# Kernel optimization log

Measured on AMD Instinct MI355X. Metric: run time of the kernel, lower is better.

## Reference

```python
"""Hybrid bidirectional encoder trunk: DEPTH layers, each with two parallel token mixers
(windowed GQA with sink logits, differential attention) merged by per-channel sigmoid
gates, followed by a gated MLP with a centred depthwise convolution.

Inputs:  x (BATCH, SEQ, D_MODEL) float32 plus per-layer parameters stacked on a leading
         DEPTH axis and one T5 relative-position bias table (N_BUCKETS, HA + HB) shared by
         all layers.
Output:  (BATCH, SEQ, D_MODEL)
"""
import math
import jax, jax.numpy as jnp
from jax import lax
import numpy as np

D_MODEL = 1024
BATCH = 8
SEQ = 2048
DEPTH = 4

HEAD_DIM = 64
HA = 8
KV_A = 2
G_A = HA // KV_A
HB = 4
WA = HA * HEAD_DIM
WB = HB * 2 * HEAD_DIM
WINDOW = 128
BLK = 128
QBLK = 128
N_BUCKETS = 32
MAX_DIST = 128
D_FF = 2816
CONV_WIDTH = 3
EPS = 1e-6
QA_W, KA_W, VA_W = WA, KV_A * HEAD_DIM, KV_A * HEAD_DIM
QB_W, KB_W, VB_W = HB * 2 * HEAD_DIM, HB * 2 * HEAD_DIM, HB * 2 * HEAD_DIM
IN_W = QA_W + KA_W + VA_W + QB_W + KB_W + VB_W


def rms_norm(x, g):
    xf = x.astype(jnp.float32)
    y = xf * lax.rsqrt(jnp.mean(xf * xf, axis=-1, keepdims=True) + EPS)
    return (y * g.astype(jnp.float32)).astype(x.dtype)


def t5_bucket(rel):
    """Bidirectional T5 bucket of relative position rel = key_pos - query_pos (int32)."""
    half = N_BUCKETS // 2
    max_exact = half // 2
    ret = jnp.where(rel > 0, half, 0)
    n = jnp.abs(rel)
    nf = jnp.maximum(n, 1).astype(jnp.float32)
    large = max_exact + (jnp.log(nf / max_exact) / math.log(MAX_DIST / max_exact)
                         * (half - max_exact)).astype(jnp.int32)
    large = jnp.minimum(large, half - 1)
    return ret + jnp.where(n < max_exact, n, large)


def windowed_gqa(q, k, v, sink, bias_tab):
    """q (B,S,HA,hd), k/v (B,S,KV_A,hd), sink (HA,), bias_tab (N_BUCKETS,HA) -> (B,S,WA)."""
    B, S = q.shape[0], q.shape[1]
    nb = S // BLK
    qb = q.reshape(B, nb, BLK, KV_A, G_A, HEAD_DIM)

    def band(t):
        tp = jnp.pad(t, ((0, 0), (BLK, BLK), (0, 0), (0, 0))).reshape(B, nb + 2, BLK, KV_A, HEAD_DIM)
        return jnp.concatenate([tp[:, :-2], tp[:, 1:-1], tp[:, 2:]], axis=2)

    kw, vw = band(k), band(v)
    s = jnp.einsum('bnqkgd,bnskd->bnkgqs', qb, kw).astype(jnp.float32) * (HEAD_DIM ** -0.5)
    rel = jnp.arange(3 * BLK)[None, :] - BLK - jnp.arange(BLK)[:, None]
    kpos = (jnp.arange(nb)[:, None] - 1) * BLK + jnp.arange(3 * BLK)[None, :]
    valid = (jnp.abs(rel) <= WINDOW)[None] & ((kpos >= 0) & (kpos < S))[:, None, :]
    bias = bias_tab[t5_bucket(rel)].astype(jnp.float32).transpose(2, 0, 1)
    s = s + bias.reshape(KV_A, G_A, BLK, 3 * BLK)
    s = jnp.where(valid[None, :, None, None], s, -jnp.inf)
    sink_col = jnp.broadcast_to(sink.astype(jnp.float32).reshape(1, 1, KV_A, G_A, 1, 1),
                                s.shape[:-1] + (1,))
    p = jax.nn.softmax(jnp.concatenate([s, sink_col], axis=-1), axis=-1)[..., :-1]
    o = jnp.einsum('bnkgqs,bnskd->bnqkgd', p.astype(v.dtype), vw)
    return o.reshape(B, S, WA)


def diff_attention(q, k, v, lam, lam_init, subln_g, bias_tab):
    """q/k (B,S,HB,2,hd), v (B,S,HB,2hd), lam scalar, bias_tab (N_BUCKETS,HB) -> (B,S,WB)."""
    B, S = q.shape[0], q.shape[1]
    nb = S // QBLK
    qblocks = q.reshape(B, nb, QBLK, HB, 2, HEAD_DIM).transpose(1, 0, 2, 3, 4, 5)
    kpos = jnp.arange(S)

    def one_block(args):
        qb, i = args
        qpos = i * QBLK + jnp.arange(QBLK)
        bias = bias_tab[t5_bucket(kpos[None, :] - qpos[:, None])].astype(jnp.float32)
        bias = bias.transpose(2, 0, 1)
        s = jnp.einsum('bqhcd,bkhcd->bhcqk', qb, k).astype(jnp.float32) * (HEAD_DIM ** -0.5)
        p = jax.nn.softmax(s + bias[None, :, None], axis=-1)
        a = p[:, :, 0] - lam * p[:, :, 1]
        return jnp.einsum('bhqk,bkhe->bqhe', a.astype(v.dtype), v)

    o = lax.map(one_block, (qblocks, jnp.arange(nb)))
    o = o.transpose(1, 0, 2, 3, 4).reshape(B, S, HB, 2 * HEAD_DIM)
    o = rms_norm(o, subln_g) * (1.0 - lam_init)
    return o.reshape(B, S, WB)


def dwconv_centred(u, w, b):
    """u (B,S,C), w (CONV_WIDTH,C), b (C,): centred depthwise conv over positions."""
    S = u.shape[1]
    pad = CONV_WIDTH // 2
    up = jnp.pad(u, ((0, 0), (pad, pad), (0, 0)))
    out = b
    for j in range(CONV_WIDTH):
        out = out + up[:, j:j + S] * w[j]
    return out


def setup_inputs(seed: int = 0) -> dict:
    key = jax.random.key(seed)
    ks = jax.random.split(key, 24)
    f32 = jnp.float32
    nrm = lambda k, shape, s: jax.random.normal(k, shape, f32) * s
    L, D = DEPTH, D_MODEL
    return {
        "x": nrm(ks[0], (BATCH, SEQ, D), 1.0),
        "ln1_g": 1.0 + nrm(ks[1], (L, D), 0.02),
        "w_in": nrm(ks[2], (L, D, IN_W), D ** -0.5),
        "qn_a": 1.0 + nrm(ks[3], (L, HEAD_DIM), 0.02),
        "kn_a": 1.0 + nrm(ks[4], (L, HEAD_DIM), 0.02),
        "sink": nrm(ks[5], (L, HA), 0.5),
        "qn_b": 1.0 + nrm(ks[6], (L, HEAD_DIM), 0.02),
        "kn_b": 1.0 + nrm(ks[7], (L, HEAD_DIM), 0.02),
        "lam_q1": nrm(ks[8], (L, HEAD_DIM), 0.1),
        "lam_k1": nrm(ks[9], (L, HEAD_DIM), 0.1),
        "lam_q2": nrm(ks[10], (L, HEAD_DIM), 0.1),
        "lam_k2": nrm(ks[11], (L, HEAD_DIM), 0.1),
        "subln_g": 1.0 + nrm(ks[12], (L, 2 * HEAD_DIM), 0.02),
        "rel_bias": nrm(ks[13], (N_BUCKETS, HA + HB), 0.5),
        "w_gate": nrm(ks[14], (L, D, 2 * D), D ** -0.5),
        "b_gate": nrm(ks[15], (L, 2 * D), 0.02),
        "w_a_proj": nrm(ks[16], (L, WA, D), WA ** -0.5),
        "w_b_proj": nrm(ks[17], (L, WB, D), WB ** -0.5),
        "w_o": nrm(ks[18], (L, D, D), D ** -0.5),
        "ln2_g": 1.0 + nrm(ks[19], (L, D), 0.02),
        "w_up": nrm(ks[20], (L, D, 2 * D_FF), D ** -0.5),
        "conv_w": nrm(ks[21], (L, CONV_WIDTH, 2 * D_FF), CONV_WIDTH ** -0.5),
        "conv_b": nrm(ks[22], (L, 2 * D_FF), 0.02),
        "w_down": nrm(ks[23], (L, D_FF, D), D_FF ** -0.5),
    }


def reference(x, ln1_g, w_in, qn_a, kn_a, sink, qn_b, kn_b, lam_q1, lam_k1, lam_q2, lam_k2,
              subln_g, rel_bias, w_gate, b_gate, w_a_proj, w_b_proj, w_o, ln2_g, w_up,
              conv_w, conv_b, w_down):
    B, S, D = x.shape
    bias_a, bias_b = rel_bias[:, :HA], rel_bias[:, HA:]
    cuts = np.cumsum([QA_W, KA_W, VA_W, QB_W, KB_W]).tolist()
    for l in range(DEPTH):
        h = rms_norm(x, ln1_g[l])
        z = h @ w_in[l]
        zqa, zka, zva, zqb, zkb, zvb = jnp.split(z, cuts, axis=-1)
        q_a = rms_norm(zqa.reshape(B, S, HA, HEAD_DIM), qn_a[l])
        k_a = rms_norm(zka.reshape(B, S, KV_A, HEAD_DIM), kn_a[l])
        v_a = zva.reshape(B, S, KV_A, HEAD_DIM)
        o_a = windowed_gqa(q_a, k_a, v_a, sink[l], bias_a)
        q_b = rms_norm(zqb.reshape(B, S, HB, 2, HEAD_DIM), qn_b[l])
        k_b = rms_norm(zkb.reshape(B, S, HB, 2, HEAD_DIM), kn_b[l])
        v_b = zvb.reshape(B, S, HB, 2 * HEAD_DIM)
        lam_init = 0.8 - 0.6 * math.exp(-0.3 * l)
        lam = (jnp.exp(jnp.sum(lam_q1[l].astype(jnp.float32) * lam_k1[l].astype(jnp.float32)))
               - jnp.exp(jnp.sum(lam_q2[l].astype(jnp.float32) * lam_k2[l].astype(jnp.float32)))
               + lam_init)
        o_b = diff_attention(q_b, k_b, v_b, lam, lam_init, subln_g[l], bias_b)
        gates = jax.nn.sigmoid(h @ w_gate[l] + b_gate[l])
        g_a, g_b = gates[..., :D], gates[..., D:]
        mix = g_a * (o_a @ w_a_proj[l]) + g_b * (o_b @ w_b_proj[l])
        x = x + mix @ w_o[l]
        h2 = rms_norm(x, ln2_g[l])
        u = dwconv_centred(h2 @ w_up[l], conv_w[l], conv_b[l])
        val, gate = u[..., :D_FF], u[..., D_FF:]
        x = x + (jax.nn.silu(gate) * val) @ w_down[l]
    return x
```

## Files before the change

kernel.hip:

```cpp
#include <hip/hip_runtime.h>
#include <cstdio>
#include <cstdint>
#include <cmath>

namespace nv {
typedef unsigned short bf16;
constexpr int D = 1024, B = 8, S = 2048, T = B * S, L = 4;
constexpr int HA = 8, KVA = 2, HB = 4, HD = 64;
constexpr int INW = 2304, GW = 2048, ZG = INW + GW;
constexpr int FF = 2816, FF2 = 2 * FF;
constexpr int C_QA = 0, C_KA = 512, C_VA = 640, C_QB = 768, C_KB = 1280, C_VB = 1792, C_G = 2304;
constexpr float EPS = 1e-6f;
constexpr float LOG2E = 1.4426950408889634f;
constexpr float C2 = 0.125f * LOG2E;

__device__ __forceinline__ float bf2f(bf16 v) { return __uint_as_float(((unsigned)v) << 16); }
__device__ __forceinline__ bf16 f2bf(float f) { unsigned u = __float_as_uint(f); return (bf16)((u + 0x7fffu + ((u >> 16) & 1u)) >> 16); }
__device__ __forceinline__ float ldf(const float* p) { return *p; }
__device__ __forceinline__ float ldf(const bf16* p) { return bf2f(*p); }

__device__ __forceinline__ int t5_bucket(int rel) {
    const int n = rel < 0 ? -rel : rel; int v;
    if (n < 8) v = n; else if (n < 12) v = 8; else if (n < 16) v = 9; else if (n < 23) v = 10; else if (n < 32) v = 11;
    else if (n < 46) v = 12; else if (n < 64) v = 13; else if (n < 91) v = 14; else v = 15;
    return (rel > 0 ? 16 : 0) + v;
}
__device__ __forceinline__ float ss16(const float* ss, int t) { const float4* p = (const float4*)(ss + (size_t)t * 16); const float4 a = p[0], b = p[1], c = p[2], d = p[3];
    return ((a.x + a.y) + (a.z + a.w)) + ((b.x + b.y) + (b.z + b.w)) + ((c.x + c.y) + (c.z + c.w)) + ((d.x + d.y) + (d.z + d.w)); }
__device__ __forceinline__ void ss16_store(float* ss, int t, float s, int lane) { if (lane < 16) ss[(size_t)t * 16 + lane] = lane == 0 ? s : 0.f; }
__device__ __forceinline__ float wave_sum(float v) {
#pragma unroll
    for (int o = 1; o < 64; o <<= 1) v += __shfl_xor(v, o);
    return v;
}
__device__ __forceinline__ float wave_max(float v) {
#pragma unroll
    for (int o = 1; o < 64; o <<= 1) v = fmaxf(v, __shfl_xor(v, o));
    return v;
}

template <typename TA>
__global__ void __launch_bounds__(256) n_gemm(const TA* __restrict__ A, int lda, const float* __restrict__ gk, const float* __restrict__ W, int ldw, float* __restrict__ C, int ldc, int K) {
    __shared__ float As[16][68];
    __shared__ float Ws[16][64];
    const int tid = threadIdx.x, tx = tid & 15, ty = tid >> 4;
    const int m0 = blockIdx.y * 64, n0 = blockIdx.x * 64;
    float acc[4][4];
#pragma unroll
    for (int i = 0; i < 4; ++i)
#pragma unroll
        for (int j = 0; j < 4; ++j) acc[i][j] = 0.f;
    for (int k0 = 0; k0 < K; k0 += 16) {
#pragma unroll
        for (int i = 0; i < 4; ++i) { const int e = tid + i * 256, r = e >> 4, c = e & 15; float v = ldf(A + (size_t)(m0 + r) * lda + k0 + c); if (gk) v *= gk[k0 + c]; As[c][r] = v; }
#pragma unroll
        for (int i = 0; i < 4; ++i) { const int e = tid + i * 256, r = e >> 6, c = e & 63; Ws[r][c] = W[(size_t)(k0 + r) * ldw + n0 + c]; }
        __syncthreads();
#pragma unroll
        for (int kk = 0; kk < 16; ++kk) {
            float a[4], b[4];
#pragma unroll
            for (int i = 0; i < 4; ++i) { a[i] = As[kk][ty * 4 + i]; b[i] = Ws[kk][tx * 4 + i]; }
#pragma unroll
            for (int i = 0; i < 4; ++i)
#pragma unroll
                for (int j = 0; j < 4; ++j) acc[i][j] += a[i] * b[j];
        }
        __syncthreads();
    }
#pragma unroll
    for (int i = 0; i < 4; ++i)
#pragma unroll
        for (int j = 0; j < 4; ++j) C[(size_t)(m0 + ty * 4 + i) * ldc + n0 + tx * 4 + j] = acc[i][j];
}

__global__ void __launch_bounds__(256) n_init_x(const float* __restrict__ x, float* __restrict__ xf, bf16* __restrict__ xb, float* __restrict__ ss) {
    const int row = blockIdx.x * 4 + (threadIdx.x >> 6), lane = threadIdx.x & 63;
    float s = 0.f;
    for (int c = lane; c < D; c += 64) { const float v = x[(size_t)row * D + c]; xf[(size_t)row * D + c] = v; xb[(size_t)row * D + c] = f2bf(v); s += v * v; }
    s = wave_sum(s);
    ss16_store(ss, row, s, lane);
}

__global__ void __launch_bounds__(256) n_post_in(const float* __restrict__ Z, const float* __restrict__ ss, const float* __restrict__ qn_a, const float* __restrict__ kn_a,
                                                 const float* __restrict__ qn_b, const float* __restrict__ kn_b, bf16* __restrict__ zg, int row0) {
    const int r = blockIdx.x, t = row0 + r, wave = threadIdx.x >> 6, lane = threadIdx.x & 63;
    const float rs = rsqrtf(ss16(ss, t) * (1.0f / D) + EPS);
    for (int g = wave; g < INW / 64; g += 4) {
        float v = Z[(size_t)r * INW + g * 64 + lane] * rs;
        const float* gain = nullptr; float sc = 1.f;
        if (g < 8) { gain = qn_a; sc = C2; } else if (g < 10) { gain = kn_a; } else if (g < 12) { } else if (g < 20) { gain = qn_b; sc = C2; } else if (g < 28) { gain = kn_b; }
        if (gain) { const float q = wave_sum(v * v); v = v * rsqrtf(q * (1.0f / 64.0f) + EPS) * gain[lane] * sc; }
        zg[(size_t)t * ZG + g * 64 + lane] = f2bf(v);
    }
}
__global__ void __launch_bounds__(256) n_post_gate(const float* __restrict__ G, const float* __restrict__ ss, const float* __restrict__ bg, bf16* __restrict__ zg, int row0) {
    const int r = blockIdx.x, t = row0 + r;
    const float rs = rsqrtf(ss16(ss, t) * (1.0f / D) + EPS);
    for (int c = threadIdx.x; c < GW; c += 256) { const float v = G[(size_t)r * GW + c] * rs + bg[c]; zg[(size_t)t * ZG + C_G + c] = f2bf(1.0f / (1.0f + __expf(-v))); }
}

__global__ void __launch_bounds__(64) n_attn_a(bf16* __restrict__ zg, const float* __restrict__ sink, const float* __restrict__ rel_bias) {
    __shared__ float qs[64]; __shared__ float ps[5 * 64];
    const int t = blockIdx.x, h = blockIdx.y, lane = threadIdx.x, b = t / S, s = t % S, kv = h >> 2;
    qs[lane] = bf2f(zg[(size_t)t * ZG + C_QA + h * 64 + lane]);
    __syncthreads();
    const int j0 = s - 128;
    float sc[5]; float m = sink[h] * LOG2E;
#pragma unroll
    for (int i = 0; i < 5; ++i) {
        const int jj = i * 64 + lane, j = j0 + jj; float v = -1e30f;
        if (jj <= 256 && j >= 0 && j < S) {
            const bf16* kp = zg + (size_t)(b * S + j) * ZG + C_KA + kv * 64; float d = 0.f;
            for (int e = 0; e < 64; ++e) d += qs[e] * bf2f(kp[e]);
            v = d + rel_bias[t5_bucket(j - s) * 12 + h] * LOG2E;
        }
        sc[i] = v; m = fmaxf(m, v);
    }
    m = wave_max(m);
    float l = 0.f;
#pragma unroll
    for (int i = 0; i < 5; ++i) { const float p = (sc[i] > -1e29f) ? exp2f(sc[i] - m) : 0.f; ps[i * 64 + lane] = p; l += p; }
    l = wave_sum(l) + exp2f(sink[h] * LOG2E - m);
    __syncthreads();
    float o = 0.f;
    for (int jj = 0; jj <= 256; ++jj) { const int j = j0 + jj; if (j >= 0 && j < S) o += ps[jj] * bf2f(zg[(size_t)(b * S + j) * ZG + C_VA + kv * 64 + lane]); }
    zg[(size_t)t * ZG + C_QA + h * 64 + lane] = f2bf(o / l);
}

__global__ void __launch_bounds__(256) n_attn_b(bf16* __restrict__ zg, const float* __restrict__ rel_bias, const float* __restrict__ lq1, const float* __restrict__ lk1,
                                               const float* __restrict__ lq2, const float* __restrict__ lk2, const float* __restrict__ subg, float lam_init) {
    __shared__ float qs[128]; __shared__ float av[S]; __shared__ float s1s[S]; __shared__ float red[8]; __shared__ float osum[256];
    const int t = blockIdx.x, h = blockIdx.y, tid = threadIdx.x, lane = tid & 63, wave = tid >> 6, b = t / S, s = t % S;
    if (tid < 128) qs[tid] = bf2f(zg[(size_t)t * ZG + C_QB + h * 128 + tid]);
    float d1 = wave_sum(lq1[lane] * lk1[lane]), d2 = wave_sum(lq2[lane] * lk2[lane]);
    const float lam = __expf(d1) - __expf(d2) + lam_init;
    __syncthreads();
    float m0 = -1e30f, m1 = -1e30f;
#pragma unroll 1
    for (int i = 0; i < 8; ++i) {
        const int j = i * 256 + tid; const bf16* kp = zg + (size_t)(b * S + j) * ZG + C_KB + h * 128; float a0 = 0.f, a1 = 0.f;
#pragma unroll 8
        for (int e = 0; e < 64; ++e) { a0 += qs[e] * bf2f(kp[e]); a1 += qs[64 + e] * bf2f(kp[64 + e]); }
        const float bi = rel_bias[t5_bucket(j - s) * 12 + 8 + h] * LOG2E;
        a0 += bi; a1 += bi; av[j] = a0; s1s[j] = a1; m0 = fmaxf(m0, a0); m1 = fmaxf(m1, a1);
    }
    m0 = wave_max(m0); m1 = wave_max(m1);
    if (lane == 0) { red[wave] = m0; red[4 + wave] = m1; }
    __syncthreads();
    m0 = fmaxf(fmaxf(red[0], red[1]), fmaxf(red[2], red[3])); m1 = fmaxf(fmaxf(red[4], red[5]), fmaxf(red[6], red[7]));
    __syncthreads();
    float l0 = 0.f, l1 = 0.f;
#pragma unroll 1
    for (int i = 0; i < 8; ++i) { const int j = i * 256 + tid; const float p0 = exp2f(av[j] - m0), p1 = exp2f(s1s[j] - m1); av[j] = p0; s1s[j] = p1; l0 += p0; l1 += p1; }
    l0 = wave_sum(l0); l1 = wave_sum(l1);
    if (lane == 0) { red[wave] = l0; red[4 + wave] = l1; }
    __syncthreads();
    l0 = (red[0] + red[1]) + (red[2] + red[3]); l1 = (red[4] + red[5]) + (red[6] + red[7]);
#pragma unroll 1
    for (int i = 0; i < 8; ++i) { const int j = i * 256 + tid; av[j] = av[j] / l0 - lam * (s1s[j] / l1); }
    __syncthreads();
    const int e = tid & 127, half = tid >> 7; float o = 0.f;
    for (int j = half * 1024; j < half * 1024 + 1024; ++j) o += av[j] * bf2f(zg[(size_t)(b * S + j) * ZG + C_VB + h * 128 + e]);
    osum[tid] = o;
    __syncthreads();
    float ov = 0.f, q = 0.f;
    if (tid < 128) { ov = osum[tid] + osum[tid + 128]; q = ov * ov; }
    q = wave_sum(q);
    __syncthreads();
    if (lane == 0) red[wave] = q;
    __syncthreads();
    const float qq = red[0] + red[1];
    if (tid < 128) zg[(size_t)t * ZG + C_QB + h * 128 + tid] = f2bf(ov * rsqrtf(qq * (1.0f / 128.0f) + EPS) * subg[tid] * (1.0f - lam_init));
}

__global__ void __launch_bounds__(256) n_post_mix(const float* __restrict__ PA, const float* __restrict__ PB, const bf16* __restrict__ zg, bf16* __restrict__ mix, int row0) {
    const int r = blockIdx.x, t = row0 + r;
    for (int c = threadIdx.x; c < D; c += 256) {
        const float ga = bf2f(zg[(size_t)t * ZG + C_G + c]), gb = bf2f(zg[(size_t)t * ZG + C_G + D + c]);
        mix[(size_t)t * D + c] = f2bf(ga * PA[(size_t)r * D + c] + gb * PB[(size_t)r * D + c]);
    }
}
__global__ void __launch_bounds__(256) n_post_res(const float* __restrict__ tmp, float* __restrict__ xf, bf16* __restrict__ xb, float* __restrict__ ss_out, int row0) {
    __shared__ float red[4];
    const int r = blockIdx.x, t = row0 + r, lane = threadIdx.x & 63, wave = threadIdx.x >> 6; float s = 0.f;
    for (int c = threadIdx.x; c < D; c += 256) { const float v = xf[(size_t)t * D + c] + tmp[(size_t)r * D + c]; xf[(size_t)t * D + c] = v; xb[(size_t)t * D + c] = f2bf(v); s += v * v; }
    s = wave_sum(s); if (lane == 0) red[wave] = s;
    __syncthreads();
    if (ss_out) ss16_store(ss_out, t, (red[0] + red[1]) + (red[2] + red[3]), threadIdx.x);
}
constexpr int HW = FF / 2;
__global__ void __launch_bounds__(256) n_post_conv(const float* __restrict__ U, const float* __restrict__ ss, const float* __restrict__ cw, const float* __restrict__ cb, bf16* __restrict__ a, int row0, int j0) {
    const int r = blockIdx.x, t = row0 + r;
    const float rs1 = rsqrtf(ss16(ss, t) * (1.0f / D) + EPS);
    const float rs0 = r > 0 ? rsqrtf(ss16(ss, t - 1) * (1.0f / D) + EPS) : 0.f;
    const float rs2 = r < S - 1 ? rsqrtf(ss16(ss, t + 1) * (1.0f / D) + EPS) : 0.f;
    for (int j = threadIdx.x; j < HW; j += 256) {
        float u[2];
#pragma unroll
        for (int gsel = 0; gsel < 2; ++gsel) {
            const int col = gsel * FF + j0 + j, uc = gsel * HW + j;
            const float y1 = U[(size_t)r * (2 * HW) + uc] * rs1;
            const float y0 = r > 0 ? U[(size_t)(r - 1) * (2 * HW) + uc] * rs0 : 0.f;
            const float y2 = r < S - 1 ? U[(size_t)(r + 1) * (2 * HW) + uc] * rs2 : 0.f;
            u[gsel] = cb[col] + cw[col] * y0 + cw[FF2 + col] * y1 + cw[2 * FF2 + col] * y2;
        }
        const float sg = u[1] / (1.0f + __expf(-u[1]));
        a[(size_t)t * FF + j0 + j] = f2bf(sg * u[0]);
    }
}
__global__ void __launch_bounds__(256) n_rowss(const float* __restrict__ xf, float* __restrict__ ss_out) {
    const int row = blockIdx.x * 4 + (threadIdx.x >> 6), lane = threadIdx.x & 63; float s = 0.f;
    for (int c = lane; c < D; c += 64) { const float v = xf[(size_t)row * D + c]; s += v * v; }
    s = wave_sum(s); ss16_store(ss_out, row, s, lane);
}
}


namespace pg8 {
using namespace nv;
#define PG8_LAS __attribute__((address_space(3)))
typedef unsigned short bf16_t;
typedef short bf16x8 __attribute__((ext_vector_type(8)));
typedef float f32x4 __attribute__((ext_vector_type(4)));
typedef unsigned u32x4 __attribute__((ext_vector_type(4)));
typedef unsigned u32x2 __attribute__((ext_vector_type(2)));
constexpr int BM = 256, BK = 64, HALF = 128, HTB = HALF * BK * 2  , STAGE_BYTES = 8 * HTB, NXCD = 8, WGM = 8;
constexpr int XOFF = 131072 + 1024;

__host__ __device__ __forceinline__ int lds_byte(int r, int c) { const int st = (r >> 4) * 2 + (c >> 5), rr = r & 15, cc = c & 31, ob = rr * 64 + cc * 2; return st * 1024 + (ob ^ (((ob >> 9) & 1) << 5)); }
__host__ __device__ __forceinline__ void stage_rc(int b, int& R, int& C) { const int st = b / 1024, sb = b % 1024, swz = sb ^ (((sb >> 9) & 1) << 5); R = (st >> 1) * 16 + swz / 64; C = (st & 1) * 32 + (swz % 64) / 2; }
__host__ __device__ __forceinline__ int perm32(int rho) { const int n = rho >> 4, i = rho & 15; return 8 * (i >> 2) + 4 * n + (i & 3); }

struct Unit { int pm, pn, z; };
typedef float f32x2 __attribute__((ext_vector_type(2))); typedef __bf16 bf16x2_t __attribute__((ext_vector_type(2)));
__device__ __forceinline__ unsigned cvt_pk_bf16(float lo, float hi) { f32x2 v = {lo, hi}; bf16x2_t b = __builtin_convertvector(v, bf16x2_t); return __builtin_bit_cast(unsigned, b); }
__device__ __forceinline__ float bflo(unsigned w) { return __uint_as_float(w << 16); }
__device__ __forceinline__ float bfhi(unsigned w) { return __uint_as_float(w & 0xffff0000u); }

struct SchedStd {
    int nM, nN, nwg, G, c; const char* A; const char* Bt; size_t at, bt;
    __device__ void init(const void* A_, int lda, const void* Bt_, int K, int M, int N, int G_, int c_) { nM = M / BM; nN = N / BM; nwg = nM * nN; G = G_; c = c_; A = (const char*)A_; Bt = (const char*)Bt_; at = (size_t)BM * lda * 2; bt = (size_t)BM * K * 2; }
    __device__ bool next(int i, Unit& u) const {
        const long L = (long)i * G + c; if (L >= nwg) return false;
        int wgid = (int)L; { const int q = nwg / NXCD, r = nwg % NXCD, xcd = wgid % NXCD, off = wgid / NXCD; wgid = (xcd < r ? xcd * (q + 1) : r * (q + 1) + (xcd - r) * q) + off; }
        const int nig = WGM * nN, gid = wgid / nig, fm = gid * WGM, gsz = (nM - fm) < WGM ? (nM - fm) : WGM;
        u.pm = fm + ((wgid % nig) % gsz); u.pn = (wgid % nig) / gsz; u.z = 0; return true;
    }
    __device__ __forceinline__ const char* aptr(const Unit& u) const { return A + (size_t)u.pm * at; }
    __device__ __forceinline__ const char* bptr(const Unit& u) const { return Bt + (size_t)u.pn * bt; }
    __device__ __forceinline__ void a_ready(const Unit&) const {}
    __device__ __forceinline__ void done(const Unit&) const {}
};
struct SchedMix {
    SchedStd b; const char* A1; const char* Bt1;
    __device__ bool next(int i, Unit& u) const { if (!b.next(i >> 1, u)) return false; u.z = i & 1; return true; }
    __device__ __forceinline__ const char* aptr(const Unit& u) const { return (u.z ? A1 : b.A) + (size_t)u.pm * b.at; }
    __device__ __forceinline__ const char* bptr(const Unit& u) const { return (u.z ? Bt1 : b.Bt) + (size_t)u.pn * b.bt; }
    __device__ __forceinline__ void a_ready(const Unit&) const {}
    __device__ __forceinline__ void done(const Unit&) const {}
};
struct SchedDown {
    SchedStd b; const float* yb; const float* cw; const float* cb; bf16_t* a;
    __device__ bool next(int i, Unit& u) const { return b.next(i, u); }
    __device__ __forceinline__ const char* aptr(const Unit& u) const { return b.aptr(u); }
    __device__ __forceinline__ const char* bptr(const Unit& u) const { return b.bptr(u); }
    __device__ __forceinline__ void a_ready(const Unit& u) const {
        const int pm = u.pm;
        if (yb)
        for (int idx = threadIdx.x; idx < 2 * FF; idx += 512) {
            const int which = idx >= FF ? 1 : 0, j = idx - which * FF;
            float uv[2];
#pragma unroll
            for (int gs = 0; gs < 2; ++gs) {
                const int col = gs * FF + j; float y0, y1, y2;
                if (which == 0) { y0 = (pm & 7) ? yb[((size_t)(pm - 1) * 4 + 3) * FF2 + col] : 0.f; y1 = yb[((size_t)pm * 4 + 0) * FF2 + col]; y2 = yb[((size_t)pm * 4 + 1) * FF2 + col]; }
                else { y0 = yb[((size_t)pm * 4 + 2) * FF2 + col]; y1 = yb[((size_t)pm * 4 + 3) * FF2 + col]; y2 = ((pm & 7) != 7) ? yb[((size_t)(pm + 1) * 4 + 0) * FF2 + col] : 0.f; }
                uv[gs] = cb[col] + cw[col] * y0 + cw[FF2 + col] * y1 + cw[2 * FF2 + col] * y2;
            }
            const float sg = uv[1] * __builtin_amdgcn_rcpf(1.0f + __builtin_amdgcn_exp2f(-uv[1] * LOG2E));
            a[(size_t)(pm * BM + which * 255) * FF + j] = f2bf(sg * uv[0]);
        }
        asm volatile("s_waitcnt vmcnt(0)" ::: "memory");
        __builtin_amdgcn_s_barrier();
        asm volatile("" ::: "memory");
    }
    __device__ __forceinline__ void done(const Unit&) const {}
};

struct EpiIn {
    static constexpr bool PERM = true, AFTER_DRAIN = false;
    __device__ static constexpr bool zero_after(const Unit&) { return true; }
    bf16_t* zg; const float* ss; const float *qn_a, *kn_a, *qn_b, *kn_b, *bg;
    __device__ __forceinline__ void operator()(f32x4 (&acc)[2][2][4][2], const Unit& u, int wr, int wc, int fr, int fq, PG8_LAS unsigned char*) const {
        const int g = u.pn * 4 + wc, colb = u.pn * BM + wc * 64 + 8 * fq;
        const float* gain = nullptr; float sc = 1.f; int mode = 0;
        if (g < 8) { gain = qn_a; sc = C2; mode = 1; } else if (g < 10) { gain = kn_a; mode = 1; } else if (g < 12) { mode = 0; } else if (g < 20) { gain = qn_b; sc = C2; mode = 1; }
        else if (g < 28) { gain = kn_b; mode = 1; } else if (g < 36) { mode = 0; } else { mode = 2; }
        f32x4 gv[2][2];
#pragma unroll
        for (int bj = 0; bj < 2; ++bj)
#pragma unroll
            for (int n = 0; n < 2; ++n) {
                if (mode == 1) gv[bj][n] = *(const f32x4*)(gain + 32 * bj + 8 * fq + 4 * n) * sc;
                else if (mode == 2) gv[bj][n] = *(const f32x4*)(bg + (colb - C_G) + 32 * bj + 4 * n);
                else gv[bj][n] = (f32x4){1.f, 1.f, 1.f, 1.f};
            }
#pragma unroll
        for (int ai = 0; ai < 2; ++ai)
#pragma unroll
            for (int m = 0; m < 4; ++m) {
                const int row = u.pm * BM + ai * HALF + wr * 64 + m * 16 + fr;
                const float rs = rsqrtf(ss16(ss, row) * (1.0f / D) + EPS);
                f32x4 v[2][2];
#pragma unroll
                for (int bj = 0; bj < 2; ++bj)
#pragma unroll
                    for (int n = 0; n < 2; ++n) v[bj][n] = acc[ai][bj][m][n] * rs;
                if (mode == 1) {
                    float q = 0.f;
#pragma unroll
                    for (int bj = 0; bj < 2; ++bj)
#pragma unroll
                        for (int n = 0; n < 2; ++n) { const f32x4 x = v[bj][n]; q += (x[0] * x[0] + x[1] * x[1]) + (x[2] * x[2] + x[3] * x[3]); }
                    q += __shfl_xor(q, 16); q += __shfl_xor(q, 32);
                    const float r2 = rsqrtf(q * (1.0f / 64.0f) + EPS);
#pragma unroll
                    for (int bj = 0; bj < 2; ++bj)
#pragma unroll
                        for (int n = 0; n < 2; ++n) v[bj][n] = v[bj][n] * r2 * gv[bj][n];
                } else if (mode == 2) {
#pragma unroll
                    for (int bj = 0; bj < 2; ++bj)
#pragma unroll
                        for (int n = 0; n < 2; ++n) { f32x4 x = v[bj][n] + gv[bj][n];
#pragma unroll
                            for (int e = 0; e < 4; ++e) x[e] = __builtin_amdgcn_rcpf(1.0f + __builtin_amdgcn_exp2f(-x[e] * LOG2E));
                            v[bj][n] = x; }
                }
                bf16_t* rowp = zg + (size_t)row * ZG + colb;
#pragma unroll
                for (int bj = 0; bj < 2; ++bj) { u32x4 w; w.x = cvt_pk_bf16(v[bj][0][0], v[bj][0][1]); w.y = cvt_pk_bf16(v[bj][0][2], v[bj][0][3]); w.z = cvt_pk_bf16(v[bj][1][0], v[bj][1][1]); w.w = cvt_pk_bf16(v[bj][1][2], v[bj][1][3]);
                    *(u32x4*)(rowp + 32 * bj) = w; }
            }
    }
};
struct EpiMix {
    static constexpr bool PERM = true, AFTER_DRAIN = false;
    __device__ static bool zero_after(const Unit& u) { return u.z != 0; }
    const bf16_t* zg; bf16_t* mix;
    __device__ __forceinline__ void operator()(f32x4 (&acc)[2][2][4][2], const Unit& u, int wr, int wc, int fr, int fq, PG8_LAS unsigned char*) const {
        const int col0 = u.pn * BM + wc * 32 + 8 * fq;
#pragma unroll
        for (int ai = 0; ai < 2; ++ai)
#pragma unroll
            for (int m = 0; m < 4; ++m) {
                const int row = u.pm * BM + ai * HALF + wr * 64 + m * 16 + fr;
#pragma unroll
                for (int bj = 0; bj < 2; ++bj) {
                    const int col = col0 + bj * HALF;
                    const u32x4 gb = *(const u32x4*)(zg + (size_t)row * ZG + C_G + D + col);
                    if (u.z == 0) {
                        const u32x4 ga = *(const u32x4*)(zg + (size_t)row * ZG + C_G + col);
                        f32x4 r0, r1;
                        r0[0] = bflo(ga.x) * __builtin_amdgcn_rcpf(bflo(gb.x)); r0[1] = bfhi(ga.x) * __builtin_amdgcn_rcpf(bfhi(gb.x)); r0[2] = bflo(ga.y) * __builtin_amdgcn_rcpf(bflo(gb.y)); r0[3] = bfhi(ga.y) * __builtin_amdgcn_rcpf(bfhi(gb.y));
                        r1[0] = bflo(ga.z) * __builtin_amdgcn_rcpf(bflo(gb.z)); r1[1] = bfhi(ga.z) * __builtin_amdgcn_rcpf(bfhi(gb.z)); r1[2] = bflo(ga.w) * __builtin_amdgcn_rcpf(bflo(gb.w)); r1[3] = bfhi(ga.w) * __builtin_amdgcn_rcpf(bfhi(gb.w));
                        acc[ai][bj][m][0] *= r0; acc[ai][bj][m][1] *= r1;
                    } else {
                        const f32x4 v0 = acc[ai][bj][m][0] * (f32x4){bflo(gb.x), bfhi(gb.x), bflo(gb.y), bfhi(gb.y)}, v1 = acc[ai][bj][m][1] * (f32x4){bflo(gb.z), bfhi(gb.z), bflo(gb.w), bfhi(gb.w)};
                        u32x4 w; w.x = cvt_pk_bf16(v0[0], v0[1]); w.y = cvt_pk_bf16(v0[2], v0[3]); w.z = cvt_pk_bf16(v1[0], v1[1]); w.w = cvt_pk_bf16(v1[2], v1[3]);
                        *(u32x4*)(mix + (size_t)row * D + col) = w;
                    }
                }
            }
    }
};
struct EpiRes {
    static constexpr bool PERM = false, AFTER_DRAIN = false;
    __device__ static constexpr bool zero_after(const Unit&) { return true; }
    const float* base; float* xf; bf16_t* xb; float* ssn;
    __device__ __forceinline__ void operator()(f32x4 (&acc)[2][2][4][2], const Unit& u, int wr, int wc, int fr, int fq, PG8_LAS unsigned char*) const {
        const int col0 = u.pn * BM + wc * 32 + 4 * fq;
#pragma unroll
        for (int ai = 0; ai < 2; ++ai)
#pragma unroll
            for (int m = 0; m < 4; ++m) {
                const int row = u.pm * BM + ai * HALF + wr * 64 + m * 16 + fr; const size_t off = (size_t)row * D + col0; float q = 0.f;
#pragma unroll
                for (int bj = 0; bj < 2; ++bj)
#pragma unroll
                    for (int n = 0; n < 2; ++n) { const f32x4 bs = *(const f32x4*)(base + off + bj * HALF + n * 16); const f32x4 o = bs + acc[ai][bj][m][n];
                        *(f32x4*)(xf + off + bj * HALF + n * 16) = o; q += (o[0] * o[0] + o[1] * o[1]) + (o[2] * o[2] + o[3] * o[3]);
                        if (xb) { u32x2 w; w.x = cvt_pk_bf16(o[0], o[1]); w.y = cvt_pk_bf16(o[2], o[3]); *(u32x2*)(xb + off + bj * HALF + n * 16) = w; } }
                if (ssn) { q += __shfl_xor(q, 16); q += __shfl_xor(q, 32); if (fq == 0) ssn[(size_t)row * 16 + u.pn * 4 + wc] = q; }
                if (m & 1) asm volatile("" ::: "memory");
            }
    }
};
#define DPPF(oldv, src, ctrl, bc) __int_as_float(__builtin_amdgcn_update_dpp(__float_as_int(oldv), __float_as_int(src), (ctrl), 0xF, 0xF, (bc)))
struct EpiUp {
    static constexpr bool PERM = true, AFTER_DRAIN = false;
    __device__ static constexpr bool zero_after(const Unit&) { return true; }
    bf16_t* a; const float* ss; const float* cw; const float* cb; float* yb;
    __device__ __forceinline__ void operator()(f32x4 (&acc)[2][2][4][2], const Unit& u, int wr, int wc, int fr, int fq, PG8_LAS unsigned char* lds) const {
        const int wid = wr * 4 + wc;
        PG8_LAS float* X = (PG8_LAS float*)(lds + XOFF);
#pragma unroll
        for (int ai = 0; ai < 2; ++ai)
#pragma unroll
            for (int m = 0; m < 4; ++m) {
                const int row = u.pm * BM + ai * HALF + wr * 64 + m * 16 + fr;
                const float rs = rsqrtf(ss16(ss, row) * (1.0f / D) + EPS);
#pragma unroll
                for (int bj = 0; bj < 2; ++bj)
#pragma unroll
                    for (int n = 0; n < 2; ++n) acc[ai][bj][m][n] *= rs;
            }
#pragma unroll
        for (int ai = 0; ai < 2; ++ai) {
            if (fr == 0) {
#pragma unroll
                for (int bj = 0; bj < 2; ++bj)
#pragma unroll
                    for (int n = 0; n < 2; ++n) *(PG8_LAS f32x4*)(X + ((wid * 2 + ai) * 2 + 0) * 64 + 32 * bj + 8 * fq + 4 * n) = acc[ai][bj][0][n];
            }
            if (fr == 15) {
#pragma unroll
                for (int bj = 0; bj < 2; ++bj)
#pragma unroll
                    for (int n = 0; n < 2; ++n) *(PG8_LAS f32x4*)(X + ((wid * 2 + ai) * 2 + 1) * 64 + 32 * bj + 8 * fq + 4 * n) = acc[ai][bj][3][n];
            }
        }
        {
            const int ccol = u.pn * 128 + wc * 32 + 8 * fq;
            if (wr == 0 && fr < 2) {
#pragma unroll
                for (int bj = 0; bj < 2; ++bj)
#pragma unroll
                    for (int n = 0; n < 2; ++n) *(f32x4*)(yb + ((size_t)u.pm * 4 + fr) * FF2 + bj * FF + ccol + 4 * n) = acc[0][bj][0][n];
            }
            if (wr == 1 && fr >= 14) {
#pragma unroll
                for (int bj = 0; bj < 2; ++bj)
#pragma unroll
                    for (int n = 0; n < 2; ++n) *(f32x4*)(yb + ((size_t)u.pm * 4 + 2 + (fr - 14)) * FF2 + bj * FF + ccol + 4 * n) = acc[1][bj][3][n];
            }
        }
        asm volatile("s_waitcnt lgkmcnt(0)" ::: "memory"); __builtin_amdgcn_s_barrier(); asm volatile("" ::: "memory");
#pragma unroll
        for (int n = 0; n < 2; ++n) {
            const int ccol = u.pn * 128 + wc * 32 + 8 * fq + 4 * n;
            f32x4 w0[2], w1[2], w2[2], bb[2];
#pragma unroll
            for (int bj = 0; bj < 2; ++bj) { w0[bj] = *(const f32x4*)(cw + bj * FF + ccol); w1[bj] = *(const f32x4*)(cw + FF2 + bj * FF + ccol); w2[bj] = *(const f32x4*)(cw + 2 * FF2 + bj * FF + ccol); bb[bj] = *(const f32x4*)(cb + bj * FF + ccol); }
#pragma unroll
            for (int ai = 0; ai < 2; ++ai) {
                const int pw = wr ? wid - 4 : wid + 4, pai = wr ? ai : 0;
                const int nw = wr ? wid - 4 : wid + 4, nai = wr ? 1 : ai;
                f32x4 xp[2], xn[2];
#pragma unroll
                for (int bj = 0; bj < 2; ++bj) { xp[bj] = *(PG8_LAS f32x4*)(X + ((pw * 2 + pai) * 2 + 1) * 64 + 32 * bj + 8 * fq + 4 * n); xn[bj] = *(PG8_LAS f32x4*)(X + ((nw * 2 + nai) * 2 + 0) * 64 + 32 * bj + 8 * fq + 4 * n); }
#pragma unroll
                for (int m = 0; m < 4; ++m) {
                    const int trow = ai * HALF + wr * 64 + m * 16 + fr;
                    float uv[2][4];
#pragma unroll
                    for (int bj = 0; bj < 2; ++bj)
#pragma unroll
                        for (int e = 0; e < 4; ++e) {
                            const float cur = acc[ai][bj][m][n][e];
                            float rp, rn;
                            if (m > 0) rp = DPPF(0.f, acc[ai][bj][m > 0 ? m - 1 : 0][n][e], 0x121, true); else rp = xp[bj][e];
                            if (m < 3) rn = DPPF(0.f, acc[ai][bj][m < 3 ? m + 1 : 3][n][e], 0x12F, true); else rn = xn[bj][e];
                            const float prev = DPPF(rp, cur, 0x111, false), next = DPPF(rn, cur, 0x101, false);
                            uv[bj][e] = bb[bj][e] + w0[bj][e] * prev + w1[bj][e] * cur + w2[bj][e] * next;
                        }
                    f32x4 o;
#pragma unroll
                    for (int e = 0; e < 4; ++e) o[e] = uv[0][e] * uv[1][e] * __builtin_amdgcn_rcpf(1.0f + __builtin_amdgcn_exp2f(-uv[1][e] * LOG2E));
                    u32x2 w; w.x = cvt_pk_bf16(o[0], o[1]); w.y = cvt_pk_bf16(o[2], o[3]);
                    if (trow != 0 && trow != 255) *(u32x2*)(a + (size_t)(u.pm * BM + trow) * FF + ccol) = w;
                    asm volatile("" ::: "memory");
                }
            }
        }
    }
};

template <class Epi, class Sched, bool ALIGN_EPI = false, bool SP2 = false>
__device__ __forceinline__ void gemm_phase(PG8_LAS unsigned char* lds, const int K, const int lda, const Sched& S, const Epi& E) {
    int tid_ = threadIdx.x; asm volatile("" : "+v"(tid_));
    const int tid = tid_, wid = __builtin_amdgcn_readfirstlane(tid >> 6), lane = tid & 63, wr = wid >> 2, wc = wid & 3, fr = lane & 15, fq = lane >> 4;
    const int nt = K / BK;
    unsigned voffA[2], voffB[2];
#pragma unroll
    for (int i = 0; i < 2; ++i) { int R, C; stage_rc(tid * 16 + i * 8192, R, C); const int Rb = Epi::PERM ? ((R & ~31) + perm32(R & 31)) : R;
        voffA[i] = (unsigned)(R * lda + C) * 2u; voffB[i] = (unsigned)(Rb * K + C) * 2u; }
    const size_t kstep = (size_t)(BK * 2);
    const size_t hstepB = (size_t)HALF * K * 2;
    const size_t hstepA = (size_t)HALF * lda * 2;
    const unsigned ldsw = (unsigned)wid * 1024u;
    const int aoff = lds_byte(wr * 64 + fr, fq * 8), boff = lds_byte(wc * 32 + fr, fq * 8);
#define PG8_SA(b, h) (((b) * 2 + (h)) * HTB)
#define PG8_SB(b, h) ((4 + (b) * 2 + (h)) * HTB)
#define PG8_STAGE(bufoff, gbase, voff) do { _Pragma("unroll") for (int _i = 0; _i < 2; ++_i) \
        __builtin_amdgcn_global_load_lds((const unsigned*)((const char*)(gbase) + (voff)[_i]), (PG8_LAS unsigned*)(lds + (bufoff) + ldsw + _i * 8192), 16, 0, 0); } while (0)
#define PG8_LDA(dst, b, h) do { _Pragma("unroll") for (int m = 0; m < 4; ++m) _Pragma("unroll") for (int k = 0; k < 2; ++k) dst[m][k] = *(const PG8_LAS bf16x8*)(lds + PG8_SA(b, h) + aoff + m * 2048 + k * 1024); } while (0)
#define PG8_LDB(dst, b, h) do { _Pragma("unroll") for (int n = 0; n < 2; ++n) _Pragma("unroll") for (int k = 0; k < 2; ++k) dst[n][k] = *(const PG8_LAS bf16x8*)(lds + PG8_SB(b, h) + boff + n * 2048 + k * 1024); } while (0)
#define PG8_MMA(ai, bj, At, Bt) do { __builtin_amdgcn_s_setprio(1); _Pragma("unroll") for (int m = 0; m < 4; ++m) _Pragma("unroll") for (int n = 0; n < 2; ++n) _Pragma("unroll") for (int k = 0; k < 2; ++k) \
        acc[ai][bj][m][n] = __builtin_amdgcn_mfma_f32_16x16x32_bf16(Bt[n][k], At[m][k], acc[ai][bj][m][n], 0, 0, 0); __builtin_amdgcn_s_setprio(0); } while (0)
#define PG8_WAIT_V(n) asm volatile("s_waitcnt vmcnt(" #n ")" ::: "memory")
#define PG8_WAIT_L(n) asm volatile("s_waitcnt lgkmcnt(" #n ")" ::: "memory")
#define PG8_BAR __builtin_amdgcn_s_barrier()
#define PG8_SCHED __builtin_amdgcn_sched_barrier(0)
    Unit cur, nxt; int ui = 0;
    if (!S.next(0, cur)) return;
    f32x4 acc[2][2][4][2];
#pragma unroll
    for (int a = 0; a < 2; ++a)
#pragma unroll
        for (int b = 0; b < 2; ++b)
#pragma unroll
            for (int m = 0; m < 4; ++m)
#pragma unroll
                for (int n = 0; n < 2; ++n) acc[a][b][m][n] = (f32x4){0.f, 0.f, 0.f, 0.f};
    bf16x8 At[4][2], B0[2][2], B1[2][2];
    const char* cA = S.aptr(cur); const char* cB = S.bptr(cur);
    S.a_ready(cur);
    if constexpr (SP2) {
        PG8_STAGE(PG8_SB(0, 0), cB, voffB); PG8_STAGE(PG8_SB(0, 1), cB + hstepB, voffB); PG8_STAGE(PG8_SA(0, 0), cA, voffA); PG8_STAGE(PG8_SA(0, 1), cA + hstepA, voffA);
        if (wr == 1) PG8_BAR;
        PG8_WAIT_V(2); PG8_BAR;
        PG8_STAGE(PG8_SB(1, 0), cB + kstep, voffB); PG8_STAGE(PG8_SA(1, 0), cA + kstep, voffA); PG8_STAGE(PG8_SB(1, 1), cB + hstepB + kstep, voffB);
        PG8_WAIT_V(6); PG8_BAR;
    } else {
        PG8_STAGE(PG8_SB(0, 0), cB, voffB); PG8_STAGE(PG8_SA(0, 0), cA, voffA); PG8_STAGE(PG8_SB(0, 1), cB + hstepB, voffB); PG8_STAGE(PG8_SA(0, 1), cA + hstepA, voffA);
        if (wr == 1) PG8_BAR;
        PG8_WAIT_V(4); PG8_BAR;
        PG8_STAGE(PG8_SB(1, 0), cB + kstep, voffB); PG8_STAGE(PG8_SA(1, 0), cA + kstep, voffA); PG8_STAGE(PG8_SB(1, 1), cB + hstepB + kstep, voffB);
        PG8_WAIT_V(6); PG8_BAR;
    }
    for (;;) {
        const bool has_next = S.next(ui + 1, nxt);
        const char* nA = has_next ? S.aptr(nxt) : cA; const char* nB = has_next ? S.bptr(nxt) : cB;
        for (int t = 0; t < nt; t += 2) {
            const bool last = (t == nt - 2);
            const char* a1 = cA + (size_t)(t + 1) * kstep;
            const char* a2 = last ? nA : cA + (size_t)(t + 2) * kstep; const char* b2 = last ? nB : cB + (size_t)(t + 2) * kstep;
            const char* a3 = a2 + kstep; const char* b3 = b2 + kstep;
            if (last && has_next) S.a_ready(nxt);
            if constexpr (SP2) {
            PG8_LDB(B0, 0, 0); PG8_LDB(B1, 0, 1); PG8_SCHED; PG8_LDA(At, 0, 0); PG8_STAGE(PG8_SA(1, 1), a1 + hstepA, voffA);
            PG8_WAIT_V(8); PG8_WAIT_L(0); PG8_BAR; PG8_MMA(0, 0, At, B0); PG8_MMA(0, 1, At, B1); PG8_BAR; PG8_SCHED;
            PG8_LDA(At, 0, 1); PG8_STAGE(PG8_SB(0, 0), b2, voffB); PG8_STAGE(PG8_SB(0, 1), b2 + hstepB, voffB); PG8_STAGE(PG8_SA(0, 0), a2, voffA);
            PG8_WAIT_V(8); PG8_WAIT_L(0); PG8_BAR; PG8_MMA(1, 0, At, B0); PG8_MMA(1, 1, At, B1); PG8_BAR; PG8_SCHED;
            PG8_LDB(B0, 1, 0); PG8_LDB(B1, 1, 1); PG8_SCHED; PG8_LDA(At, 1, 0); PG8_STAGE(PG8_SA(0, 1), a2 + hstepA, voffA);
            PG8_WAIT_V(8); PG8_WAIT_L(0); PG8_BAR; PG8_MMA(0, 0, At, B0); PG8_MMA(0, 1, At, B1); PG8_BAR; PG8_SCHED;
            PG8_LDA(At, 1, 1); PG8_STAGE(PG8_SB(1, 0), b3, voffB); PG8_STAGE(PG8_SB(1, 1), b3 + hstepB, voffB); PG8_STAGE(PG8_SA(1, 0), a3, voffA);
            PG8_WAIT_V(8); PG8_WAIT_L(0); PG8_BAR; PG8_MMA(1, 0, At, B0); PG8_MMA(1, 1, At, B1); PG8_BAR; PG8_SCHED;
            } else {
            PG8_LDB(B0, 0, 0); PG8_SCHED; PG8_LDA(At, 0, 0); PG8_STAGE(PG8_SA(1, 1), a1 + hstepA, voffA);
            PG8_WAIT_L(8); PG8_BAR; PG8_WAIT_L(0); PG8_MMA(0, 0, At, B0); PG8_BAR; PG8_SCHED;
            PG8_LDB(B1, 0, 1); PG8_STAGE(PG8_SB(0, 0), b2, voffB);
            PG8_BAR; PG8_WAIT_L(0); PG8_MMA(0, 1, At, B1); PG8_BAR;
            PG8_LDA(At, 0, 1); PG8_STAGE(PG8_SA(0, 0), a2, voffA);
            PG8_BAR; PG8_WAIT_L(0); PG8_MMA(1, 0, At, B0); PG8_BAR; PG8_SCHED;
            PG8_STAGE(PG8_SB(0, 1), b2 + hstepB, voffB);
            PG8_WAIT_V(6); PG8_BAR; PG8_MMA(1, 1, At, B1); PG8_BAR;
            PG8_LDB(B0, 1, 0); PG8_SCHED; PG8_LDA(At, 1, 0); PG8_STAGE(PG8_SA(0, 1), a2 + hstepA, voffA);
            PG8_WAIT_L(8); PG8_BAR; PG8_WAIT_L(0); PG8_MMA(0, 0, At, B0); PG8_BAR; PG8_SCHED;
            PG8_LDB(B1, 1, 1); PG8_STAGE(PG8_SB(1, 0), b3, voffB);
            PG8_BAR; PG8_WAIT_L(0); PG8_MMA(0, 1, At, B1); PG8_BAR;
            PG8_LDA(At, 1, 1); PG8_STAGE(PG8_SA(1, 0), a3, voffA);
            PG8_BAR; PG8_WAIT_L(0); PG8_MMA(1, 0, At, B0); PG8_BAR; PG8_SCHED;
            PG8_STAGE(PG8_SB(1, 1), b3 + hstepB, voffB);
            PG8_WAIT_V(6); PG8_BAR; PG8_MMA(1, 1, At, B1); PG8_BAR;
            }
        }
        if constexpr (ALIGN_EPI) { if (wr == 0) PG8_BAR; }
        if constexpr (!Epi::AFTER_DRAIN) { E(acc, cur, wr, wc, fr, fq, lds); S.done(cur); }
        if (!has_next) break;
        if (Epi::zero_after(cur)) {
#pragma unroll
        for (int a = 0; a < 2; ++a)
#pragma unroll
            for (int b = 0; b < 2; ++b)
#pragma unroll
                for (int m = 0; m < 4; ++m)
#pragma unroll
                    for (int n = 0; n < 2; ++n) acc[a][b][m][n] = (f32x4){0.f, 0.f, 0.f, 0.f};
        }
        cur = nxt; cA = nA; cB = nB; ++ui;
        if constexpr (ALIGN_EPI) { if (wr == 1) PG8_BAR; }
    }
    PG8_WAIT_V(0);
    if constexpr (!ALIGN_EPI) { if (wr == 0) PG8_BAR; }
    PG8_BAR;
    if constexpr (Epi::AFTER_DRAIN) { E.fused(acc, cur, wr, wc, fr, fq, lds, wid, lane); S.done(cur); }
#undef PG8_SA
#undef PG8_SB
#undef PG8_STAGE
#undef PG8_LDA
#undef PG8_LDB
#undef PG8_MMA
#undef PG8_WAIT_V
#undef PG8_WAIT_L
#undef PG8_BAR
#undef PG8_SCHED
}
}

namespace att {
using namespace nv;
#define ALAS __attribute__((address_space(3)))
typedef short bf16x8 __attribute__((ext_vector_type(8)));
typedef short s16x4 __attribute__((ext_vector_type(4)));
typedef float f32x16 __attribute__((ext_vector_type(16)));
typedef float f32x4 __attribute__((ext_vector_type(4)));
typedef unsigned u32x4 __attribute__((ext_vector_type(4)));
typedef unsigned u32x2 __attribute__((ext_vector_type(2)));
typedef short v4i16_t __attribute__((ext_vector_type(4)));
typedef float f32x2_t __attribute__((ext_vector_type(2))); typedef __bf16 bf16x2_t __attribute__((ext_vector_type(2)));
constexpr int LUT_OFF = 98304, LUT_STRIDE = 520, GT_OFF = LUT_OFF + 4 * LUT_STRIDE * 4;
constexpr float NEG = -30000.f, THR = 6.f;
__device__ __forceinline__ unsigned cvtpk(float lo, float hi) { f32x2_t v = {lo, hi}; bf16x2_t b = __builtin_convertvector(v, bf16x2_t); return __builtin_bit_cast(unsigned, b); }
__device__ __forceinline__ s16x4 vtr(ALAS const unsigned char* p) { return __builtin_bit_cast(s16x4, __builtin_amdgcn_ds_read_tr16_b64_v4i16((ALAS v4i16_t*)p)); }
__device__ __forceinline__ float swap_add(float v) { auto rr = __builtin_amdgcn_permlane32_swap(__float_as_uint(v), __float_as_uint(v), false, false); return __uint_as_float(rr[0]) + __uint_as_float(rr[1]); }
__device__ __forceinline__ float swap_max(float v) { auto rr = __builtin_amdgcn_permlane32_swap(__float_as_uint(v), __float_as_uint(v), false, false); return fmaxf(__uint_as_float(rr[0]), __uint_as_float(rr[1])); }
#define MX3(a, b, c) __builtin_fmaxf(__builtin_fmaxf((a), (b)), (c))

template <bool ISB, int VAR = 0>
__device__ __forceinline__ void attn_unit(ALAS unsigned char* lds, bf16* zg, const float* __restrict__ lutg, int b, int hsel, int q0, const float* __restrict__ sinkp, float lam, float osc, const float* __restrict__ subg, bf16* odry) {
    int tid_ = threadIdx.x; asm volatile("" : "+v"(tid_));
    const int tid = tid_, lane = tid & 63, r32 = lane & 31, hi = lane >> 5; const int wid = __builtin_amdgcn_readfirstlane(tid >> 6);
    constexpr int BUF_B = 32768, BUF_A = 16384;
    constexpr int NDV = ISB ? 4 : 2, BUF = ISB ? BUF_B : BUF_A, VOFF = ISB ? 16384 : 8192;
    const int map = ISB ? (wid >> 2) : 0, qsub = ISB ? (wid & 3) : (wid & 1), gsel = ISB ? 0 : (wid >> 1);
    const int head = ISB ? hsel : hsel * 4 + gsel;
    const int qrow0 = q0 + 32 * qsub;
    const int qcol = ISB ? (C_QB + head * 128 + map * 64) : (C_QA + head * 64);
    const int kcol = ISB ? (C_KB + head * 128) : (C_KA + hsel * 64);
    const int vcol = ISB ? (C_VB + head * 128) : (C_VA + hsel * 64);
    const size_t rowbase = (size_t)b * S;
    int kt0 = 0, kt1 = S / 64;
    if (!ISB) { kt0 = q0 / 64 - 2; if (kt0 < 0) kt0 = 0; kt1 = q0 / 64 + 3; if (kt1 > S / 64) kt1 = S / 64; }
    ALAS float* lut = (ALAS float*)(lds + LUT_OFF);
    ALAS float* gt = (ALAS float*)(lds + GT_OFF);
    if (ISB) { const float* src = lutg + (8 + head) * LUT_STRIDE; for (int i = tid; i < LUT_STRIDE; i += 512) lut[i] = src[i]; if (tid < 128) gt[tid] = subg[tid] * osc; }
    else { const float* src = lutg + (hsel * 4) * LUT_STRIDE; for (int i = tid; i < 4 * LUT_STRIDE; i += 512) lut[i] = src[i]; }
    bf16x8 qr[4];
    { const bf16* qp = zg + (rowbase + qrow0 + r32) * ZG + qcol + hi * 8;
#pragma unroll
      for (int d0 = 0; d0 < 4; ++d0) qr[d0] = *(const bf16x8*)(qp + d0 * 16); }
#define ATT_ISSUE(t, bo) do { const size_t kr_ = rowbase + (size_t)(t) * 64; \
        if (ISB) { _Pragma("unroll") for (int i_ = 0; i_ < 2; ++i_) { const int p_ = wid * 2 + i_; \
            __builtin_amdgcn_global_load_lds((const unsigned*)(zg + (kr_ + lane) * ZG + kcol + (p_ >> 3) * 64 + (p_ & 7) * 8), (ALAS unsigned*)(lds + (bo) + p_ * 1024), 16, 0, 0); \
            __builtin_amdgcn_global_load_lds((const unsigned*)(zg + (kr_ + 16 * (p_ & 3) + (lane >> 2)) * ZG + vcol + 32 * (p_ >> 2) + 8 * (lane & 3)), (ALAS unsigned*)(lds + (bo) + VOFF + p_ * 1024), 16, 0, 0); } } \
        else { \
            __builtin_amdgcn_global_load_lds((const unsigned*)(zg + (kr_ + lane) * ZG + kcol + wid * 8), (ALAS unsigned*)(lds + (bo) + wid * 1024), 16, 0, 0); \
            __builtin_amdgcn_global_load_lds((const unsigned*)(zg + (kr_ + 16 * (wid & 3) + (lane >> 2)) * ZG + vcol + 32 * (wid >> 2) + 8 * (lane & 3)), (ALAS unsigned*)(lds + (bo) + VOFF + wid * 1024), 16, 0, 0); } } while (0)
    float mhat = 0.f, l = 0.f;
    f32x16 o[NDV];
#pragma unroll
    for (int d = 0; d < NDV; ++d)
#pragma unroll
        for (int r = 0; r < 16; ++r) o[d][r] = 0.f;
    const int kfo = (ISB ? map * 8192 : 0) + hi * 1024 + r32 * 16;
    const int vfo = VOFF + ((lane >> 4) & 1) * 32 + (lane & 3) * 8 + (4 * hi + ((lane & 15) >> 2)) * 64;
    ATT_ISSUE(kt0, 0);
#pragma unroll 1
    for (int t = kt0; t < kt1; ++t) {
        const int bo = ((t - kt0) & 1) * BUF;
        asm volatile("s_waitcnt vmcnt(0)" ::: "memory");
        __syncthreads();
        if (t + 1 < kt1) ATT_ISSUE(t + 1, bo ^ BUF);
        const int kb = t * 64;
        bool near = true; float cfar = 0.f;
        if (ISB) { if (kb - qrow0 - 31 >= 91) { near = false; cfar = lut[256 + 128]; } else if (kb + 63 - qrow0 <= -91) { near = false; cfar = lut[256 - 128]; } }
        const float c0 = cfar - mhat;
        f32x16 p0, p1;
#pragma unroll
        for (int r = 0; r < 16; ++r) { p0[r] = c0; p1[r] = c0; }
        {
            ALAS const unsigned char* kp = lds + bo + kfo;
            bf16x8 kf[8];
#pragma unroll
            for (int d0 = 0; d0 < 4; ++d0) { kf[2 * d0] = *(ALAS const bf16x8*)(kp + d0 * 2048); kf[2 * d0 + 1] = *(ALAS const bf16x8*)(kp + d0 * 2048 + 512); }
            __builtin_amdgcn_sched_barrier(0);
#pragma unroll
            for (int d0 = 0; d0 < 4; ++d0) {
                p0 = __builtin_amdgcn_mfma_f32_32x32x16_bf16(kf[2 * d0], qr[d0], p0, 0, 0, 0);
                p1 = __builtin_amdgcn_mfma_f32_32x32x16_bf16(kf[2 * d0 + 1], qr[d0], p1, 0, 0, 0);
            }
        }
        if (near) {
            ALAS const float* lp = lut + gsel * LUT_STRIDE + (kb - (qrow0 + r32) + 256 + 4 * hi);
#pragma unroll
            for (int r = 0; r < 16; ++r) { p0[r] += lp[(r & 3) + 8 * (r >> 2)]; p1[r] += lp[32 + (r & 3) + 8 * (r >> 2)]; }
        }
        float rm;
        { float a = MX3(p0[0], p0[1], p1[0]), c = MX3(p0[2], p0[3], p1[1]); a = MX3(a, p1[2], p1[3]);
#pragma unroll
          for (int r = 4; r < 16; r += 4) { a = MX3(a, p0[r], p0[r + 1]); c = MX3(c, p0[r + 2], p0[r + 3]); a = MX3(a, p1[r], p1[r + 1]); c = MX3(c, p1[r + 2], p1[r + 3]); }
          rm = swap_max(__builtin_fmaxf(a, c)); }
        const bool first = (t == kt0);
        if (first || __any(rm > THR)) {
            const float dl = first ? rm : __builtin_fmaxf(rm, 0.f);
            mhat += dl;
#pragma unroll
            for (int r = 0; r < 16; ++r) { p0[r] -= dl; p1[r] -= dl; }
            if (!first) { const float f = __builtin_amdgcn_exp2f(-dl); l *= f;
#pragma unroll
                for (int d = 0; d < NDV; ++d)
#pragma unroll
                    for (int r = 0; r < 16; ++r) o[d][r] *= f; }
        }
        float sacc = 0.f;
#pragma unroll
        for (int r = 0; r < 16; ++r) { p0[r] = __builtin_amdgcn_exp2f(p0[r]); p1[r] = __builtin_amdgcn_exp2f(p1[r]); sacc += p0[r] + p1[r]; }
        l += sacc;
        u32x4 pw[4];
        pw[0] = (u32x4){cvtpk(p0[0], p0[1]), cvtpk(p0[2], p0[3]), cvtpk(p0[4], p0[5]), cvtpk(p0[6], p0[7])};
        pw[1] = (u32x4){cvtpk(p0[8], p0[9]), cvtpk(p0[10], p0[11]), cvtpk(p0[12], p0[13]), cvtpk(p0[14], p0[15])};
        pw[2] = (u32x4){cvtpk(p1[0], p1[1]), cvtpk(p1[2], p1[3]), cvtpk(p1[4], p1[5]), cvtpk(p1[6], p1[7])};
        pw[3] = (u32x4){cvtpk(p1[8], p1[9]), cvtpk(p1[10], p1[11]), cvtpk(p1[12], p1[13]), cvtpk(p1[14], p1[15])};
        {
            ALAS const unsigned char* vp = lds + bo + vfo;
            s16x4 va[8], vb[8];
#define ATT_LDV(dst, d) do { _Pragma("unroll") for (int ks = 0; ks < 4; ++ks) { dst[2 * ks] = vtr(vp + (d) * 4096 + ks * 1024); dst[2 * ks + 1] = vtr(vp + (d) * 4096 + ks * 1024 + 512); } } while (0)
#define ATT_VF(src, ks) (bf16x8){src[2 * (ks)][0], src[2 * (ks)][1], src[2 * (ks)][2], src[2 * (ks)][3], src[2 * (ks) + 1][0], src[2 * (ks) + 1][1], src[2 * (ks) + 1][2], src[2 * (ks) + 1][3]}
#define ATT_PV(src, d) do { _Pragma("unroll") for (int ks = 0; ks < 4; ++ks) o[d] = __builtin_amdgcn_mfma_f32_32x32x16_bf16(ATT_VF(src, ks), __builtin_bit_cast(bf16x8, pw[ks]), o[d], 0, 0, 0); } while (0)
#define ATT_SB() __builtin_amdgcn_sched_barrier(0)
            ATT_LDV(va, 0); ATT_SB();
            ATT_LDV(vb, 1); ATT_SB();
            ATT_PV(va, 0); ATT_SB();
            if (NDV == 4) {
                ATT_LDV(va, 2); ATT_SB();
                ATT_PV(vb, 1); ATT_SB();
                ATT_LDV(vb, 3); ATT_SB();
                ATT_PV(va, 2); ATT_SB();
                ATT_PV(vb, 3);
            } else {
                ATT_PV(vb, 1);
            }
#undef ATT_LDV
#undef ATT_VF
#undef ATT_PV
#undef ATT_SB
        }
    }
#undef ATT_ISSUE
    l = swap_add(l);
    if (!ISB) l += __builtin_amdgcn_exp2f(sinkp[head] * LOG2E - mhat);
    const float inv = 1.0f / l;
    bf16* orow = odry ? odry + (rowbase + qrow0 + r32) * D + (ISB ? (512 + head * 128) : (head * 64)) : zg + (rowbase + qrow0 + r32) * ZG + (ISB ? (C_QB + head * 128) : (C_QA + head * 64));
    if (ISB) {
        __syncthreads();
        ALAS float* cs = (ALAS float*)lds;
        if (map == 1) { const float sc = -lam * inv;
#pragma unroll
            for (int d = 0; d < NDV; ++d)
#pragma unroll
                for (int r = 0; r < 16; ++r) cs[(qsub * 64 + d * 16 + r) * 64 + lane] = o[d][r] * sc; }
        __syncthreads();
        if (map == 0) {
            float q = 0.f;
#pragma unroll
            for (int d = 0; d < NDV; ++d)
#pragma unroll
                for (int r = 0; r < 16; ++r) { const float v = o[d][r] * inv + cs[(qsub * 64 + d * 16 + r) * 64 + lane]; o[d][r] = v; q += v * v; }
            q = swap_add(q);
            const float rstd = rsqrtf(q * (1.0f / 128.0f) + EPS);
#pragma unroll
            for (int d = 0; d < NDV; ++d)
#pragma unroll
                for (int g4 = 0; g4 < 4; ++g4) { const int dv0 = 32 * d + 8 * g4 + 4 * hi; const f32x4 gv = *(ALAS const f32x4*)(gt + dv0);
                    u32x2 w; w.x = cvtpk(o[d][4 * g4] * rstd * gv[0], o[d][4 * g4 + 1] * rstd * gv[1]); w.y = cvtpk(o[d][4 * g4 + 2] * rstd * gv[2], o[d][4 * g4 + 3] * rstd * gv[3]);
                    *(u32x2*)(orow + dv0) = w; }
        }
    } else {
#pragma unroll
        for (int d = 0; d < NDV; ++d)
#pragma unroll
            for (int g4 = 0; g4 < 4; ++g4) { const int dv0 = 32 * d + 8 * g4 + 4 * hi;
                u32x2 w; w.x = cvtpk(o[d][4 * g4] * inv, o[d][4 * g4 + 1] * inv); w.y = cvtpk(o[d][4 * g4 + 2] * inv, o[d][4 * g4 + 3] * inv);
                *(u32x2*)(orow + dv0) = w; }
    }
    __syncthreads();
}
#undef MX3
}

#ifndef MK_VAR
#define MK_VAR 0
#endif
namespace mk {
using namespace nv;
constexpr int NWAVES = 8;
constexpr size_t MiB = 1u << 20;
constexpr size_t WS_CTL = 0, CTL_ZERO_BYTES = 1 * MiB;
constexpr size_t WS_LUT = 512 * 1024;
constexpr size_t WS_SS = 1 * MiB;
constexpr size_t WS_XB = 6 * MiB;
constexpr size_t WS_ZG = 38 * MiB;
constexpr size_t WS_A = 38 * MiB;
constexpr size_t WS_YB = 126 * MiB;
constexpr size_t WS_MIX = 174 * MiB;
constexpr size_t WS_W = 206 * MiB;
constexpr size_t WL_IN = 0, WL_A = (size_t)ZG * D, WL_B = WL_A + (size_t)D * 512, WL_O = WL_B + (size_t)D * 512, WL_UP = WL_O + (size_t)D * D, WL_DN = WL_UP + (size_t)FF2 * D, WL_END = WL_DN + (size_t)D * FF;
constexpr size_t WS_TMPA = 322 * MiB, WS_TMPB = 344 * MiB;
constexpr size_t WS_END = 352 * MiB;
static_assert(WS_W + 4 * WL_END * 2 <= WS_TMPA && WS_YB + (size_t)64 * 4 * FF2 * 4 <= WS_MIX && WS_A + (size_t)T * FF * 2 <= WS_YB, "d_ws map");
constexpr int CW_BAR = 4096;
constexpr int N_PHASES = 1 + 6 * L;
constexpr int RING_OFF = 0, RING_BYTES = 131072, LDSCTL_OFF = RING_BYTES, MISC_OFF = LDSCTL_OFF + 320;
constexpr int LDS_BYTES = 147456;
static_assert(pg8::XOFF + 8192 <= LDS_BYTES && MISC_OFF + 128 <= pg8::XOFF, "LDS map");

#define GAS __attribute__((address_space(1)))
#define LAS __attribute__((address_space(3)))
typedef unsigned v4u __attribute__((ext_vector_type(4)));
typedef float f32x4 __attribute__((ext_vector_type(4)));
typedef GAS unsigned gu32;
#define RLX_AGENT __ATOMIC_RELAXED, __HIP_MEMORY_SCOPE_AGENT
#define LDS_WAIT() asm volatile("s_waitcnt lgkmcnt(0)" ::: "memory")
#define VM_WAIT() asm volatile("s_waitcnt vmcnt(0)" ::: "memory")
__device__ __forceinline__ unsigned f2bfu(float f) { unsigned u = __builtin_bit_cast(unsigned, f); return (u + 0x7fffu + ((u >> 16) & 1u)) >> 16; }
__device__ __forceinline__ unsigned pk2(float lo, float hi) { return f2bfu(lo) | (f2bfu(hi) << 16); }

#define XB_TMO      128
#define XB_XCNT(j)  (256  + 64 * (j))
#define XB_XSUB(j)  (1280 + 64 * (j))
#define XB_XGEN(j)  (2304 + 64 * (j))
#define XB_TOP      3328
#define XB_TOPGEN   3392
#define XCD_BAR_WORDS 3456
#define XB_SPIN_CAP (1u << 18)

__device__ __forceinline__ unsigned xb_ld(unsigned* p)              { return __hip_atomic_load(p, __ATOMIC_RELAXED, __HIP_MEMORY_SCOPE_AGENT); }
__device__ __forceinline__ unsigned xb_add(unsigned* p, unsigned v) { return __hip_atomic_fetch_add(p, v, __ATOMIC_RELAXED, __HIP_MEMORY_SCOPE_AGENT); }
__device__ __forceinline__ unsigned xb_xcc_id() { return (unsigned)__builtin_amdgcn_s_getreg((3 << 11) | 20) & 0xFu; }
#define XB_SPIN(cond, bar) do { unsigned _sp = 0; while (cond) { __builtin_amdgcn_s_sleep(1); \
    if ((++_sp & 255u) == 0u) { if (xb_ld(&(bar)[XB_TMO])) break; if (_sp > XB_SPIN_CAP) { atomicAdd(&(bar)[XB_TMO], 1u); break; } } } } while (0)

struct XcdBarrier {
    unsigned* bar; unsigned x;
    volatile LAS unsigned* st;
};

__device__ __forceinline__ XcdBarrier xcd_barrier_post(unsigned* bar, volatile LAS unsigned* st) {
    XcdBarrier b; b.bar = bar; b.x = xb_xcc_id(); b.st = st;
    if (threadIdx.x == 0) (void)xb_add(&bar[XB_XCNT(b.x)], 1u);
    return b;
}
__device__ __forceinline__ void xcd_barrier_complete(unsigned* bar, unsigned x, unsigned& nloc, unsigned& nx) {
    const unsigned G = gridDim.x * gridDim.y * gridDim.z;
    unsigned sum, cnt, mine, sp = 0u;
    for (;;) {
        sum = 0u; cnt = 0u; mine = 0u;
#pragma unroll
        for (unsigned j = 0; j < 16; ++j) { const unsigned c = xb_ld(&bar[XB_XCNT(j)]); sum += c; cnt += (c > 0u) ? 1u : 0u; mine = (j == x) ? c : mine; }
        if (sum == G) break;
        __builtin_amdgcn_s_sleep(1);
        if ((++sp & 255u) == 0u) { if (xb_ld(&bar[XB_TMO])) break; if (sp > XB_SPIN_CAP) { atomicAdd(&bar[XB_TMO], 1u); break; } }
    }
    nloc = mine > 0u ? mine : 1u; nx = cnt > 0u ? cnt : 1u;
}

__device__ __forceinline__ void xcd_barrier(const XcdBarrier& b) {
    asm volatile("s_waitcnt vmcnt(0)" ::: "memory");
    __syncthreads();
    if (threadIdx.x == 0) {
        unsigned* bar = b.bar;
        __builtin_amdgcn_s_waitcnt(0);
        unsigned nloc = b.st[0], nx = b.st[1];
        if (nloc == 0u) { xcd_barrier_complete(bar, b.x, nloc, nx); b.st[0] = nloc; b.st[1] = nx; }
        const unsigned old = xb_add(&bar[XB_XSUB(b.x)], 1u);
        const unsigned gen = old / nloc;
        if (old + 1u == (gen + 1u) * nloc) {
            __builtin_amdgcn_fence(__ATOMIC_RELEASE, "agent");
            asm volatile("s_waitcnt vmcnt(0)" ::: "memory");
            const unsigned og = xb_add(&bar[XB_TOP], 1u);
            const unsigned tg = og / nx;
            if (og + 1u == (tg + 1u) * nx) xb_add(&bar[XB_TOPGEN], 1u);
            else XB_SPIN(xb_ld(&bar[XB_TOPGEN]) == tg, bar);
            __builtin_amdgcn_fence(__ATOMIC_ACQUIRE, "agent");
            xb_add(&bar[XB_XGEN(b.x)], 1u);
            asm volatile("s_waitcnt vmcnt(0)" ::: "memory");
        } else {
            XB_SPIN(xb_ld(&bar[XB_XGEN(b.x)]) == gen, bar);
            __builtin_amdgcn_fence(__ATOMIC_ACQUIRE, "agent");
            asm volatile("s_waitcnt vmcnt(0)" ::: "memory");
        }
    }
    __syncthreads();
}


struct Args { const float* in[24]; float* out; unsigned char* ws; int ph_lo, ph_hi, li, pad; };

__device__ __forceinline__ void p0_transpose_item(const float* __restrict__ W, int ldw, int K, int k0, int n0, bf16* __restrict__ WT, int vrow0, const float* __restrict__ gain, LAS float* scr, int lane) {
    float v[32];
    const float* wp = W + (size_t)(k0 + (lane >> 5)) * ldw + n0 + (lane & 31);
#pragma unroll
    for (int i = 0; i < 32; ++i) v[i] = __builtin_nontemporal_load(wp + (size_t)(2 * i) * ldw);
    if (gain) {
#pragma unroll
        for (int i = 0; i < 32; ++i) v[i] *= gain[k0 + 2 * i + (lane >> 5)];
    }
#pragma unroll
    for (int i = 0; i < 32; ++i) scr[(2 * i + (lane >> 5)) * 33 + (lane & 31)] = v[i];
    LDS_WAIT(); asm volatile("" ::: "memory");
    const int c = lane & 7;
#pragma unroll
    for (int j = 0; j < 4; ++j) { const int n = (lane >> 3) + 8 * j; const LAS float* s = scr + (8 * c) * 33 + n;
        v4u o; o.x = pk2(s[0 * 33], s[1 * 33]); o.y = pk2(s[2 * 33], s[3 * 33]); o.z = pk2(s[4 * 33], s[5 * 33]); o.w = pk2(s[6 * 33], s[7 * 33]);
        *(GAS v4u*)(WT + (size_t)(vrow0 + n) * K + k0 + 8 * c) = o; }
    LDS_WAIT(); asm volatile("" ::: "memory");
}
__device__ __forceinline__ int vrow_in(int c) { const int pn = c >> 8, cr = c & 255, wc = cr >> 6, bj = (cr >> 5) & 1; return pn * 256 + bj * 128 + wc * 32; }
__device__ __forceinline__ int vrow_up(int c) { const int gs = c >= FF ? 1 : 0, cc = c - gs * FF, pn = cc >> 7, wc = (cc >> 5) & 3; return pn * 256 + gs * 128 + wc * 32; }

__global__ void __launch_bounds__(NWAVES * 64, 2) skel_fwd(Args args) {
    extern __shared__ __attribute__((aligned(16))) unsigned char lds_raw[];
    LAS unsigned char* lds = (LAS unsigned char*)lds_raw;
    volatile LAS unsigned* MISC = (volatile LAS unsigned*)(lds + MISC_OFF);
    const int G = gridDim.x; int vcu; { const int bx = blockIdx.x; vcu = (G % 8 == 0) ? (bx % 8) * (G / 8) + bx / 8 : bx; }
    unsigned char* ws = args.ws;
    gu32* ctl = (gu32*)(ws + WS_CTL);
    float* ss = (float*)(ws + WS_SS); bf16* xb = (bf16*)(ws + WS_XB); bf16* zg = (bf16*)(ws + WS_ZG); bf16* abuf = (bf16*)(ws + WS_A); float* yb = (float*)(ws + WS_YB);
    bf16* mix = (bf16*)(ws + WS_MIX); bf16* wbase = (bf16*)(ws + WS_W); float* xf = args.out;
    float* lutg = (float*)(ws + WS_LUT);
    for (int u = threadIdx.x; u < (LDS_BYTES - LDSCTL_OFF) / 4; u += NWAVES * 64) ((LAS unsigned*)(lds + LDSCTL_OFF))[u] = 0u;
    __syncthreads();
    XcdBarrier bar = xcd_barrier_post((unsigned*)(ctl + CW_BAR) + args.li * XCD_BAR_WORDS, MISC + 8);

#pragma unroll 1
    for (int ph = args.ph_lo; ph < args.ph_hi; ++ph) {
        const int l = ph > 0 ? (ph - 1) / 6 : 0, p = ph > 0 ? (ph - 1) % 6 + 1 : 0;
        bf16* wl = wbase + (size_t)l * WL_END;
        float* ss1 = ss + (size_t)((2 * l) & 3) * T * 16; float* ss2 = ss + (size_t)((2 * l + 1) & 3) * T * 16; float* ss3 = (l + 1 < L) ? ss + (size_t)((2 * l + 2) & 3) * T * 16 : nullptr;
#ifndef MK_ONLY
#define MK_ONLY 0x7f
#endif
        const int dupp = ((args.pad >> 8) & 0xff) - 1;
#pragma unroll 1
        for (int rep = (p == dupp) ? 0 : 1; rep < 2; ++rep) {
        if (p == 0 && (MK_ONLY & 1)) {
            int tid0 = threadIdx.x; asm volatile("" : "+v"(tid0));
            const int lane0 = tid0 & 63, wave = __builtin_amdgcn_readfirstlane(tid0 >> 6);
            LAS float* scr = (LAS float*)(lds + RING_OFF + wave * 16384);
            const int gw = vcu * NWAVES + wave, NGW = G * NWAVES;
            constexpr int I_IN = (D / 64) * (INW / 32), I_G = (D / 64) * (GW / 32), I_A = (512 / 64) * (D / 32), I_O = (D / 64) * (D / 32), I_UP = (D / 64) * (FF2 / 32), I_DN = (FF / 64) * (D / 32);
            constexpr int I_LAYER = I_IN + I_G + 2 * I_A + I_O + I_UP + I_DN;
            for (int i = gw * 64 + lane0; i < 12 * att::LUT_STRIDE; i += NGW * 64) { const int hh = i / att::LUT_STRIDE, j = i - hh * att::LUT_STRIDE, rel = j - 256, ar = rel < 0 ? -rel : rel;
                float v = 0.f; if (j <= 512) v = (hh < 8 && ar > 128) ? att::NEG : args.in[13][t5_bucket(rel) * 12 + hh] * LOG2E;
                lutg[i] = v; }
            for (int it = gw; it < L * I_LAYER; it += NGW) {
                const int ll = it / I_LAYER; int r = it - ll * I_LAYER; bf16* w = wbase + (size_t)ll * WL_END;
                if (r < I_IN) { const int nb = r % (INW / 32), kb = r / (INW / 32); p0_transpose_item(args.in[2] + (size_t)ll * D * INW, INW, D, 64 * kb, 32 * nb, w + WL_IN, vrow_in(32 * nb), args.in[1] + ll * D, scr, lane0); continue; } r -= I_IN;
                if (r < I_G) { const int nb = r % (GW / 32), kb = r / (GW / 32); p0_transpose_item(args.in[14] + (size_t)ll * D * GW, GW, D, 64 * kb, 32 * nb, w + WL_IN, vrow_in(INW + 32 * nb), args.in[1] + ll * D, scr, lane0); continue; } r -= I_G;
                if (r < I_A) { const int nb = r % (D / 32), kb = r / (D / 32); p0_transpose_item(args.in[16] + (size_t)ll * 512 * D, D, 512, 64 * kb, 32 * nb, w + WL_A, 32 * nb, nullptr, scr, lane0); continue; } r -= I_A;
                if (r < I_A) { const int nb = r % (D / 32), kb = r / (D / 32); p0_transpose_item(args.in[17] + (size_t)ll * 512 * D, D, 512, 64 * kb, 32 * nb, w + WL_B, 32 * nb, nullptr, scr, lane0); continue; } r -= I_A;
                if (r < I_O) { const int nb = r % (D / 32), kb = r / (D / 32); p0_transpose_item(args.in[18] + (size_t)ll * D * D, D, D, 64 * kb, 32 * nb, w + WL_O, 32 * nb, nullptr, scr, lane0); continue; } r -= I_O;
                if (r < I_UP) { const int nb = r % (FF2 / 32), kb = r / (FF2 / 32); p0_transpose_item(args.in[20] + (size_t)ll * D * FF2, FF2, D, 64 * kb, 32 * nb, w + WL_UP, vrow_up(32 * nb), args.in[19] + ll * D, scr, lane0); continue; } r -= I_UP;
                { const int nb = r % (D / 32), kb = r / (D / 32); p0_transpose_item(args.in[23] + (size_t)ll * FF * D, D, FF, 64 * kb, 32 * nb, w + WL_DN, 32 * nb, nullptr, scr, lane0); }
            }
            for (int m = gw; m < T; m += 2 * NGW) {
                const int m2 = m + NGW;
                const GAS f32x4* xr = (const GAS f32x4*)(args.in[0] + (size_t)m * D) + lane0; const GAS f32x4* xr2 = (const GAS f32x4*)(args.in[0] + (size_t)m2 * D) + lane0;
                GAS unsigned long long* o8 = (GAS unsigned long long*)(xb + (size_t)m * D) + lane0; GAS unsigned long long* o82 = (GAS unsigned long long*)(xb + (size_t)m2 * D) + lane0;
                f32x4 va[4], vb[4];
#pragma unroll
                for (int j = 0; j < 4; ++j) { va[j] = xr[64 * j]; vb[j] = xr2[64 * j]; }
                float s = 0.f, s2 = 0.f;
#pragma unroll
                for (int j = 0; j < 4; ++j) { const f32x4 v = va[j], w = vb[j]; s += (v.x * v.x + v.y * v.y) + (v.z * v.z + v.w * v.w); s2 += (w.x * w.x + w.y * w.y) + (w.z * w.z + w.w * w.w);
                    o8[64 * j] = (unsigned long long)pk2(v.x, v.y) | ((unsigned long long)pk2(v.z, v.w) << 32); o82[64 * j] = (unsigned long long)pk2(w.x, w.y) | ((unsigned long long)pk2(w.z, w.w) << 32); }
                s = wave_sum(s); s2 = wave_sum(s2);
                ss16_store(ss, m, s, lane0); ss16_store(ss, m2, s2, lane0);
            }
        } else if (p == 1 && (MK_ONLY & 2)) {
            pg8::SchedStd S; S.init(xb, D, wl + WL_IN, D, T, ZG, G, (int)blockIdx.x);
            pg8::EpiIn E{zg, ss1, args.in[3] + l * 64, args.in[4] + l * 64, args.in[6] + l * 64, args.in[7] + l * 64, args.in[15] + l * GW};
            pg8::gemm_phase<pg8::EpiIn, pg8::SchedStd, true, true>(lds + RING_OFF, D, D, S, E);
        } else if (p == 2 && (MK_ONLY & 4)) {
            const float lam_init = 0.8f - 0.6f * __expf(-0.3f * (float)l);
            int ln = threadIdx.x; asm volatile("" : "+v"(ln)); ln &= 63;
            const float d1 = wave_sum(args.in[8][l * 64 + ln] * args.in[9][l * 64 + ln]), d2 = wave_sum(args.in[10][l * 64 + ln] * args.in[11][l * 64 + ln]);
            const float lam = __expf(d1) - __expf(d2) + lam_init;
            const int dsel = args.pad >> 16;
            if (rep == 1 || dsel != 2)
            for (int ui = vcu; ui < 512; ui += G) { const int bh = ui >> 4, qb = ui & 15; if (rep == 0) att::attn_unit<true, MK_VAR>(lds, zg, lutg, bh >> 2, bh & 3, qb * 128, nullptr, lam, 1.0f - lam_init, args.in[12] + l * 128, mix);
                else att::attn_unit<true, 0>(lds, zg, lutg, bh >> 2, bh & 3, qb * 128, nullptr, lam, 1.0f - lam_init, args.in[12] + l * 128, nullptr); }
            if (rep == 1 || dsel != 1)
            for (int ui = vcu; ui < 512; ui += G) { const int bk = ui >> 5, qb = ui & 31; att::attn_unit<false>(lds, zg, lutg, bk >> 1, bk & 1, qb * 64, args.in[5] + l * HA, 0.f, 0.f, nullptr, rep == 0 ? mix : nullptr); }
        } else if (p == 3 && (MK_ONLY & 8)) {
            pg8::SchedMix S; S.b.init(zg + C_QA, ZG, wl + WL_A, 512, T, D, G, (int)blockIdx.x); S.A1 = (const char*)(zg + C_QB); S.Bt1 = (const char*)(wl + WL_B);
            pg8::EpiMix E{zg, mix};
            pg8::gemm_phase<pg8::EpiMix, pg8::SchedMix, true, true>(lds + RING_OFF, 512, ZG, S, E);
        } else if (p == 4 && (MK_ONLY & 16)) {
            pg8::SchedStd S; S.init(mix, D, wl + WL_O, D, T, D, G, (int)blockIdx.x);
            pg8::EpiRes E{l == 0 ? args.in[0] : xf, xf, xb, ss2};
            pg8::gemm_phase<pg8::EpiRes, pg8::SchedStd, true, true>(lds + RING_OFF, D, D, S, E);
        } else if (p == 5 && (MK_ONLY & 32)) {
            pg8::SchedStd S; S.init(xb, D, wl + WL_UP, D, T, FF2, G, (int)blockIdx.x);
            pg8::EpiUp E{abuf, ss2, args.in[21] + (size_t)l * 3 * FF2, args.in[22] + (size_t)l * FF2, yb};
            pg8::gemm_phase<pg8::EpiUp, pg8::SchedStd, true, true>(lds + RING_OFF, D, D, S, E);
        } else if (MK_ONLY & 64) {
            pg8::SchedDown S; S.b.init(abuf, FF, wl + WL_DN, FF, T, D, G, (int)blockIdx.x); S.yb = (args.pad & 1) ? nullptr : yb; S.cw = args.in[21] + (size_t)l * 3 * FF2; S.cb = args.in[22] + (size_t)l * FF2; S.a = abuf;
            pg8::EpiRes E{xf, xf, ss3 ? xb : nullptr, ss3};
            pg8::gemm_phase<pg8::EpiRes, pg8::SchedDown, true, true>(lds + RING_OFF, FF, FF, S, E);
        }
        }
        if (ph + 1 < args.ph_hi) xcd_barrier(bar);
    }
}
}

#ifndef MK_MODE
#define MK_MODE 0x7f
#endif
extern "C" void kernel_launch(void* const* d_in, const int* in_sizes, int n_in, void* d_out, int out_size, void* d_ws, size_t ws_size, hipStream_t stream) {
    using namespace nv;
    static int grid = 0;
    if (grid == 0) {
        if (n_in != 24 || out_size != T * D || ws_size < mk::WS_END) { fprintf(stderr, "kernel_launch: unexpected shapes (n_in %d, out %d, ws %zu)\n", n_in, out_size, ws_size); grid = -1; return; }
        int dev = 0, cus = 0, per_cu = 0;
        if (hipGetDevice(&dev) != hipSuccess || hipDeviceGetAttribute(&cus, hipDeviceAttributeMultiprocessorCount, dev) != hipSuccess) { grid = -1; return; }
        if (hipFuncSetAttribute((const void*)mk::skel_fwd, hipFuncAttributeMaxDynamicSharedMemorySize, mk::LDS_BYTES) != hipSuccess) { fprintf(stderr, "kernel_launch: hipFuncSetAttribute failed\n"); grid = -1; return; }
        if (hipOccupancyMaxActiveBlocksPerMultiprocessor(&per_cu, (const void*)mk::skel_fwd, mk::NWAVES * 64, mk::LDS_BYTES) != hipSuccess || per_cu < 1) fprintf(stderr, "kernel_launch: occupancy query says %d\n", per_cu);
        (void)hipGetLastError();
        grid = cus;
    }
    if (grid < 0) return;
    const float* in[24]; for (int i = 0; i < 24; ++i) in[i] = (const float*)d_in[i];
    unsigned char* ws = (unsigned char*)d_ws;
    float* xf = (float*)d_out; float* ss = (float*)(ws + mk::WS_SS); bf16* xb = (bf16*)(ws + mk::WS_XB); bf16* zg = (bf16*)(ws + mk::WS_ZG); bf16* abuf = (bf16*)(ws + mk::WS_A);
    bf16* mix = (bf16*)(ws + mk::WS_MIX); float* tmpA = (float*)(ws + mk::WS_TMPA); float* tmpB = (float*)(ws + mk::WS_TMPB);
    if (hipMemsetAsync(ws + mk::WS_CTL, 0, mk::CTL_ZERO_BYTES, stream) != hipSuccess) { fprintf(stderr, "kernel_launch: memset failed\n"); return; }
    mk::Args a{}; for (int i = 0; i < 24; ++i) a.in[i] = in[i]; a.out = xf; a.ws = ws;
    int li = 0;
#define MK_RUN(lo, hi) do { a.ph_lo = (lo); a.ph_hi = (hi); a.li = li++; hipLaunchKernelGGL(mk::skel_fwd, dim3(grid), dim3(mk::NWAVES * 64), mk::LDS_BYTES, stream, a); } while (0)
#ifndef MK_DUP
#define MK_DUP 0
#endif
#define MK_DSEL 0
    if (MK_MODE == 0x7f) { a.pad = (MK_DUP << 8) | (MK_DSEL << 16); MK_RUN(0, mk::N_PHASES); return; }
    MK_RUN(0, 1);
    for (int l = 0; l < L; ++l) {
        const float lam_init = 0.8f - 0.6f * expf(-0.3f * (float)l);
        float* ss1 = ss + (size_t)((2 * l) & 3) * T * 16; float* ss2 = ss + (size_t)((2 * l + 1) & 3) * T * 16; float* ss3 = (l + 1 < L) ? ss + (size_t)((2 * l + 2) & 3) * T * 16 : nullptr;
        const int pb = 1 + 6 * l;
        if (MK_MODE & 2) MK_RUN(pb, pb + 1);
        else for (int b = 0; b < B; ++b) { const int row0 = b * S;
            n_gemm<bf16><<<dim3(INW / 64, S / 64), 256, 0, stream>>>(xb + (size_t)row0 * D, D, in[1] + l * D, in[2] + (size_t)l * D * INW, INW, tmpA, INW, D);
            n_post_in<<<S, 256, 0, stream>>>(tmpA, ss1, in[3] + l * 64, in[4] + l * 64, in[6] + l * 64, in[7] + l * 64, zg, row0);
            n_gemm<bf16><<<dim3(GW / 64, S / 64), 256, 0, stream>>>(xb + (size_t)row0 * D, D, in[1] + l * D, in[14] + (size_t)l * D * GW, GW, tmpA, GW, D);
            n_post_gate<<<S, 256, 0, stream>>>(tmpA, ss1, in[15] + l * GW, zg, row0); }
        if (MK_MODE & 4) MK_RUN(pb + 1, pb + 2);
        else { n_attn_a<<<dim3(T, HA), 64, 0, stream>>>(zg, in[5] + l * HA, in[13]);
               n_attn_b<<<dim3(T, HB), 256, 0, stream>>>(zg, in[13], in[8] + l * 64, in[9] + l * 64, in[10] + l * 64, in[11] + l * 64, in[12] + l * 128, lam_init); }
        if (MK_MODE & 8) MK_RUN(pb + 2, pb + 3);
        else for (int b = 0; b < B; ++b) { const int row0 = b * S;
            n_gemm<bf16><<<dim3(D / 64, S / 64), 256, 0, stream>>>(zg + (size_t)row0 * ZG + C_QA, ZG, nullptr, in[16] + (size_t)l * 512 * D, D, tmpA, D, 512);
            n_gemm<bf16><<<dim3(D / 64, S / 64), 256, 0, stream>>>(zg + (size_t)row0 * ZG + C_QB, ZG, nullptr, in[17] + (size_t)l * 512 * D, D, tmpB, D, 512);
            n_post_mix<<<S, 256, 0, stream>>>(tmpA, tmpB, zg, mix, row0); }
        if (MK_MODE & 16) MK_RUN(pb + 3, pb + 4);
        else for (int b = 0; b < B; ++b) { const int row0 = b * S;
            n_gemm<bf16><<<dim3(D / 64, S / 64), 256, 0, stream>>>(mix + (size_t)row0 * D, D, nullptr, in[18] + (size_t)l * D * D, D, tmpA, D, D);
            n_post_res<<<S, 256, 0, stream>>>(tmpA, xf, xb, ss2, row0); }
        if ((MK_MODE & 32) && (MK_MODE & 64)) { MK_RUN(pb + 4, pb + 6); }
        else {
            for (int b = 0; b < B; ++b) { const int row0 = b * S;
                for (int hf = 0; hf < 2; ++hf) { const int j0 = hf * HW;
                    n_gemm<bf16><<<dim3(HW / 64, S / 64), 256, 0, stream>>>(xb + (size_t)row0 * D, D, in[19] + l * D, in[20] + (size_t)l * D * FF2 + j0, FF2, tmpA, 2 * HW, D);
                    n_gemm<bf16><<<dim3(HW / 64, S / 64), 256, 0, stream>>>(xb + (size_t)row0 * D, D, in[19] + l * D, in[20] + (size_t)l * D * FF2 + FF + j0, FF2, tmpA + HW, 2 * HW, D);
                    n_post_conv<<<S, 256, 0, stream>>>(tmpA, ss2, in[21] + (size_t)l * 3 * FF2, in[22] + (size_t)l * FF2, abuf, row0, j0); } }
            if (MK_MODE & 64) { a.pad = 1; MK_RUN(pb + 5, pb + 6); a.pad = 0; }
            else for (int b = 0; b < B; ++b) { const int row0 = b * S;
                n_gemm<bf16><<<dim3(D / 64, S / 64), 256, 0, stream>>>(abuf + (size_t)row0 * FF, FF, nullptr, in[23] + (size_t)l * FF * D, D, tmpA, D, FF);
                n_post_res<<<S, 256, 0, stream>>>(tmpA, xf, xb, ss3, row0); }
        }
    }
}
```

Baseline: 3.272 ms.

## Software-pipeline attention QK and PV across tiles with triple-buffered loads

The attention inner loop is restructured so the QK^T MFMAs for tile i overlap the softmax finish and PV MFMAs of tile i-1, using two ping-ponged score register sets. The B (full-range) path moves to a triple-buffered LDS ring, and the windowed A path now prefetches all its key/value tiles up front. Bias lookup tables are loaded once per phase for all heads instead of per unit, and loads go through an inline-asm global_load_lds helper with pointers advanced incrementally. This raises register pressure and LDS usage, and the change also adds debug knobs (MK_EDUP, MK_VAR paths, fixed scheduling) that are off by default.

```diff
diff --git a/kernel.hip b/kernel.hip
--- a/kernel.hip
+++ b/kernel.hip
@@ -2,6 +2,7 @@
 #include <cstdio>
 #include <cstdint>
 #include <cmath>
+#define MK_EDUP 0
 
 namespace nv {
 typedef unsigned short bf16;
@@ -239,13 +240,13 @@
 __device__ __forceinline__ float bfhi(unsigned w) { return __uint_as_float(w & 0xffff0000u); }
 
 struct SchedStd {
-    int nM, nN, nwg, G, c; const char* A; const char* Bt; size_t at, bt;
-    __device__ void init(const void* A_, int lda, const void* Bt_, int K, int M, int N, int G_, int c_) { nM = M / BM; nN = N / BM; nwg = nM * nN; G = G_; c = c_; A = (const char*)A_; Bt = (const char*)Bt_; at = (size_t)BM * lda * 2; bt = (size_t)BM * K * 2; }
+    int nM, nN, nwg, G, c, fix; const char* A; const char* Bt; size_t at, bt;
+    __device__ void init(const void* A_, int lda, const void* Bt_, int K, int M, int N, int G_, int c_) { fix = 0; nM = M / BM; nN = N / BM; nwg = nM * nN; G = G_; c = c_; A = (const char*)A_; Bt = (const char*)Bt_; at = (size_t)BM * lda * 2; bt = (size_t)BM * K * 2; }
     __device__ bool next(int i, Unit& u) const {
         const long L = (long)i * G + c; if (L >= nwg) return false;
         int wgid = (int)L; { const int q = nwg / NXCD, r = nwg % NXCD, xcd = wgid % NXCD, off = wgid / NXCD; wgid = (xcd < r ? xcd * (q + 1) : r * (q + 1) + (xcd - r) * q) + off; }
         const int nig = WGM * nN, gid = wgid / nig, fm = gid * WGM, gsz = (nM - fm) < WGM ? (nM - fm) : WGM;
-        u.pm = fm + ((wgid % nig) % gsz); u.pn = (wgid % nig) / gsz; u.z = 0; return true;
+        u.pm = fm + ((wgid % nig) % gsz); u.pn = (wgid % nig) / gsz; u.z = 0; if (fix) { u.pm = 0; u.pn = 0; } return true;
     }
     __device__ __forceinline__ const char* aptr(const Unit& u) const { return A + (size_t)u.pm * at; }
     __device__ __forceinline__ const char* bptr(const Unit& u) const { return Bt + (size_t)u.pn * bt; }
@@ -291,8 +292,20 @@
 struct EpiIn {
     static constexpr bool PERM = true, AFTER_DRAIN = false;
     __device__ static constexpr bool zero_after(const Unit&) { return true; }
-    bf16_t* zg; const float* ss; const float *qn_a, *kn_a, *qn_b, *kn_b, *bg;
+    bf16_t* zg; const float* ss; const float *qn_a, *kn_a, *qn_b, *kn_b, *bg; int dup;
     __device__ __forceinline__ void operator()(f32x4 (&acc)[2][2][4][2], const Unit& u, int wr, int wc, int fr, int fq, PG8_LAS unsigned char*) const {
+#pragma unroll
+        for (int rep_ = 0; rep_ <= ((MK_EDUP & 2) ? 1 : 0); ++rep_) {
+        if (rep_) {
+#pragma unroll
+            for (int ai = 0; ai < 2; ++ai)
+#pragma unroll
+                for (int bj = 0; bj < 2; ++bj)
+#pragma unroll
+                    for (int m = 0; m < 4; ++m)
+#pragma unroll
+                        for (int n = 0; n < 2; ++n) asm volatile("" : "+v"(acc[ai][bj][m][n]) :: "memory");
+        }
         const int g = u.pn * 4 + wc, colb = u.pn * BM + wc * 64 + 8 * fq;
         const float* gain = nullptr; float sc = 1.f; int mode = 0;
         if (g < 8) { gain = qn_a; sc = C2; mode = 1; } else if (g < 10) { gain = kn_a; mode = 1; } else if (g < 12) { mode = 0; } else if (g < 20) { gain = qn_b; sc = C2; mode = 1; }
@@ -343,6 +356,7 @@
                 for (int bj = 0; bj < 2; ++bj) { u32x4 w; w.x = cvt_pk_bf16(v[bj][0][0], v[bj][0][1]); w.y = cvt_pk_bf16(v[bj][0][2], v[bj][0][3]); w.z = cvt_pk_bf16(v[bj][1][0], v[bj][1][1]); w.w = cvt_pk_bf16(v[bj][1][2], v[bj][1][3]);
                     *(u32x4*)(rowp + 32 * bj) = w; }
             }
+        }
     }
 };
 struct EpiMix {
@@ -401,7 +415,7 @@
 struct EpiUp {
     static constexpr bool PERM = true, AFTER_DRAIN = false;
     __device__ static constexpr bool zero_after(const Unit&) { return true; }
-    bf16_t* a; const float* ss; const float* cw; const float* cb; float* yb;
+    bf16_t* a; const float* ss; const float* cw; const float* cb; float* yb; int dup;
     __device__ __forceinline__ void operator()(f32x4 (&acc)[2][2][4][2], const Unit& u, int wr, int wc, int fr, int fq, PG8_LAS unsigned char* lds) const {
         const int wid = wr * 4 + wc;
         PG8_LAS float* X = (PG8_LAS float*)(lds + XOFF);
@@ -447,6 +461,18 @@
             }
         }
         asm volatile("s_waitcnt lgkmcnt(0)" ::: "memory"); __builtin_amdgcn_s_barrier(); asm volatile("" ::: "memory");
+#pragma unroll
+        for (int rep_ = 0; rep_ <= ((MK_EDUP & 1) ? 1 : 0); ++rep_) {
+        if (rep_) {
+#pragma unroll
+            for (int ai = 0; ai < 2; ++ai)
+#pragma unroll
+                for (int bj = 0; bj < 2; ++bj)
+#pragma unroll
+                    for (int m = 0; m < 4; ++m)
+#pragma unroll
+                        for (int n = 0; n < 2; ++n) asm volatile("" : "+v"(acc[ai][bj][m][n]) :: "memory");
+        }
 #pragma unroll
         for (int n = 0; n < 2; ++n) {
             const int ccol = u.pn * 128 + wc * 32 + 8 * fq + 4 * n;
@@ -483,6 +509,7 @@
                     asm volatile("" ::: "memory");
                 }
             }
+        }
         }
     }
 };
@@ -621,20 +648,29 @@
 typedef unsigned u32x2 __attribute__((ext_vector_type(2)));
 typedef short v4i16_t __attribute__((ext_vector_type(4)));
 typedef float f32x2_t __attribute__((ext_vector_type(2))); typedef __bf16 bf16x2_t __attribute__((ext_vector_type(2)));
-constexpr int LUT_OFF = 98304, LUT_STRIDE = 520, GT_OFF = LUT_OFF + 4 * LUT_STRIDE * 4;
+constexpr int LUT_OFF = 98304, LUT_STRIDE = 520, GT_OFF = LUT_OFF + 12 * LUT_STRIDE * 4;
+static_assert(GT_OFF + 512 <= 131072, "attention tables inside the ring region");
 constexpr float NEG = -30000.f, THR = 6.f;
 __device__ __forceinline__ unsigned cvtpk(float lo, float hi) { f32x2_t v = {lo, hi}; bf16x2_t b = __builtin_convertvector(v, bf16x2_t); return __builtin_bit_cast(unsigned, b); }
 __device__ __forceinline__ s16x4 vtr(ALAS const unsigned char* p) { return __builtin_bit_cast(s16x4, __builtin_amdgcn_ds_read_tr16_b64_v4i16((ALAS v4i16_t*)p)); }
+__device__ __forceinline__ void glds16(const void* gsrc, unsigned lds_dst) { unsigned keep;
+    asm volatile("s_mov_b32 %0, m0\n\ts_mov_b32 m0, %2\n\ts_nop 0\n\tglobal_load_lds_dwordx4 %1, off\n\ts_mov_b32 m0, %0" : "=&s"(keep) : "v"(gsrc), "s"(lds_dst) : "memory"); }
 __device__ __forceinline__ float swap_add(float v) { auto rr = __builtin_amdgcn_permlane32_swap(__float_as_uint(v), __float_as_uint(v), false, false); return __uint_as_float(rr[0]) + __uint_as_float(rr[1]); }
 __device__ __forceinline__ float swap_max(float v) { auto rr = __builtin_amdgcn_permlane32_swap(__float_as_uint(v), __float_as_uint(v), false, false); return fmaxf(__uint_as_float(rr[0]), __uint_as_float(rr[1])); }
 #define MX3(a, b, c) __builtin_fmaxf(__builtin_fmaxf((a), (b)), (c))
 
+__device__ __forceinline__ void attn_tables(ALAS unsigned char* lds, const float* __restrict__ lutg, const float* __restrict__ subg, float osc) {
+    int tid = threadIdx.x; asm volatile("" : "+v"(tid));
+    ALAS float* lut = (ALAS float*)(lds + LUT_OFF); ALAS float* gt = (ALAS float*)(lds + GT_OFF);
+    for (int i = tid; i < 12 * LUT_STRIDE; i += 512) lut[i] = lutg[i];
+    if (tid < 128) gt[tid] = subg[tid] * osc;
+    __syncthreads();
+}
 template <bool ISB, int VAR = 0>
 __device__ __forceinline__ void attn_unit(ALAS unsigned char* lds, bf16* zg, const float* __restrict__ lutg, int b, int hsel, int q0, const float* __restrict__ sinkp, float lam, float osc, const float* __restrict__ subg, bf16* odry) {
     int tid_ = threadIdx.x; asm volatile("" : "+v"(tid_));
     const int tid = tid_, lane = tid & 63, r32 = lane & 31, hi = lane >> 5; const int wid = __builtin_amdgcn_readfirstlane(tid >> 6);
-    constexpr int BUF_B = 32768, BUF_A = 16384;
-    constexpr int NDV = ISB ? 4 : 2, BUF = ISB ? BUF_B : BUF_A, VOFF = ISB ? 16384 : 8192;
+    constexpr int NDV = ISB ? 4 : 2, BUF = ISB ? 32768 : 16384, VOFF = ISB ? 16384 : 8192;
     const int map = ISB ? (wid >> 2) : 0, qsub = ISB ? (wid & 3) : (wid & 1), gsel = ISB ? 0 : (wid >> 1);
     const int head = ISB ? hsel : hsel * 4 + gsel;
     const int qrow0 = q0 + 32 * qsub;
@@ -644,21 +680,26 @@
     const size_t rowbase = (size_t)b * S;
     int kt0 = 0, kt1 = S / 64;
     if (!ISB) { kt0 = q0 / 64 - 2; if (kt0 < 0) kt0 = 0; kt1 = q0 / 64 + 3; if (kt1 > S / 64) kt1 = S / 64; }
-    ALAS float* lut = (ALAS float*)(lds + LUT_OFF);
+    const int nt = kt1 - kt0;
+    ALAS float* lut = (ALAS float*)(lds + LUT_OFF) + (ISB ? 8 + head : hsel * 4 + gsel) * LUT_STRIDE;
     ALAS float* gt = (ALAS float*)(lds + GT_OFF);
-    if (ISB) { const float* src = lutg + (8 + head) * LUT_STRIDE; for (int i = tid; i < LUT_STRIDE; i += 512) lut[i] = src[i]; if (tid < 128) gt[tid] = subg[tid] * osc; }
-    else { const float* src = lutg + (hsel * 4) * LUT_STRIDE; for (int i = tid; i < 4 * LUT_STRIDE; i += 512) lut[i] = src[i]; }
+    const float sink2 = ISB ? 0.f : sinkp[head] * LOG2E;
     bf16x8 qr[4];
     { const bf16* qp = zg + (rowbase + qrow0 + r32) * ZG + qcol + hi * 8;
 #pragma unroll
       for (int d0 = 0; d0 < 4; ++d0) qr[d0] = *(const bf16x8*)(qp + d0 * 16); }
-#define ATT_ISSUE(t, bo) do { const size_t kr_ = rowbase + (size_t)(t) * 64; \
-        if (ISB) { _Pragma("unroll") for (int i_ = 0; i_ < 2; ++i_) { const int p_ = wid * 2 + i_; \
-            __builtin_amdgcn_global_load_lds((const unsigned*)(zg + (kr_ + lane) * ZG + kcol + (p_ >> 3) * 64 + (p_ & 7) * 8), (ALAS unsigned*)(lds + (bo) + p_ * 1024), 16, 0, 0); \
-            __builtin_amdgcn_global_load_lds((const unsigned*)(zg + (kr_ + 16 * (p_ & 3) + (lane >> 2)) * ZG + vcol + 32 * (p_ >> 2) + 8 * (lane & 3)), (ALAS unsigned*)(lds + (bo) + VOFF + p_ * 1024), 16, 0, 0); } } \
-        else { \
-            __builtin_amdgcn_global_load_lds((const unsigned*)(zg + (kr_ + lane) * ZG + kcol + wid * 8), (ALAS unsigned*)(lds + (bo) + wid * 1024), 16, 0, 0); \
-            __builtin_amdgcn_global_load_lds((const unsigned*)(zg + (kr_ + 16 * (wid & 3) + (lane >> 2)) * ZG + vcol + 32 * (wid >> 2) + 8 * (lane & 3)), (ALAS unsigned*)(lds + (bo) + VOFF + wid * 1024), 16, 0, 0); } } while (0)
+    const unsigned lds0 = (unsigned)(size_t)lds;
+    const bf16* kp_[2]; const bf16* vp_[2];
+#pragma unroll
+    for (int i_ = 0; i_ < 2; ++i_) { const int p_ = ISB ? wid * 2 + i_ : wid;
+        kp_[i_] = zg + (rowbase + (size_t)kt0 * 64 + lane) * ZG + kcol + (ISB ? (p_ >> 3) * 64 + (p_ & 7) * 8 : wid * 8);
+        vp_[i_] = zg + (rowbase + (size_t)kt0 * 64 + 16 * (p_ & 3) + (lane >> 2)) * ZG + vcol + 32 * (p_ >> 2) + 8 * (lane & 3); }
+#define ATT_ISSUE(bo) do { \
+        _Pragma("unroll") for (int i_ = 0; i_ < (ISB ? 2 : 1); ++i_) { const int p_ = ISB ? wid * 2 + i_ : wid; \
+            glds16(kp_[i_], (unsigned)__builtin_amdgcn_readfirstlane((int)(lds0 + (bo) + p_ * 1024))); \
+            glds16(vp_[i_], (unsigned)__builtin_amdgcn_readfirstlane((int)(lds0 + (bo) + VOFF + p_ * 1024))); \
+            kp_[i_] += 64 * ZG; vp_[i_] += 64 * ZG; } } while (0)
+#define ATT_SB() __builtin_amdgcn_sched_barrier(0)
     float mhat = 0.f, l = 0.f;
     f32x16 o[NDV];
 #pragma unroll
@@ -667,91 +708,82 @@
         for (int r = 0; r < 16; ++r) o[d][r] = 0.f;
     const int kfo = (ISB ? map * 8192 : 0) + hi * 1024 + r32 * 16;
     const int vfo = VOFF + ((lane >> 4) & 1) * 32 + (lane & 3) * 8 + (4 * hi + ((lane & 15) >> 2)) * 64;
-    ATT_ISSUE(kt0, 0);
-#pragma unroll 1
-    for (int t = kt0; t < kt1; ++t) {
-        const int bo = ((t - kt0) & 1) * BUF;
-        asm volatile("s_waitcnt vmcnt(0)" ::: "memory");
-        __syncthreads();
-        if (t + 1 < kt1) ATT_ISSUE(t + 1, bo ^ BUF);
-        const int kb = t * 64;
-        bool near = true; float cfar = 0.f;
-        if (ISB) { if (kb - qrow0 - 31 >= 91) { near = false; cfar = lut[256 + 128]; } else if (kb + 63 - qrow0 <= -91) { near = false; cfar = lut[256 - 128]; } }
-        const float c0 = cfar - mhat;
-        f32x16 p0, p1;
-#pragma unroll
-        for (int r = 0; r < 16; ++r) { p0[r] = c0; p1[r] = c0; }
-        {
-            ALAS const unsigned char* kp = lds + bo + kfo;
-            bf16x8 kf[8];
-#pragma unroll
-            for (int d0 = 0; d0 < 4; ++d0) { kf[2 * d0] = *(ALAS const bf16x8*)(kp + d0 * 2048); kf[2 * d0 + 1] = *(ALAS const bf16x8*)(kp + d0 * 2048 + 512); }
-            __builtin_amdgcn_sched_barrier(0);
-#pragma unroll
-            for (int d0 = 0; d0 < 4; ++d0) {
-                p0 = __builtin_amdgcn_mfma_f32_32x32x16_bf16(kf[2 * d0], qr[d0], p0, 0, 0, 0);
-                p1 = __builtin_amdgcn_mfma_f32_32x32x16_bf16(kf[2 * d0 + 1], qr[d0], p1, 0, 0, 0);
-            }
-        }
-        if (near) {
-            ALAS const float* lp = lut + gsel * LUT_STRIDE + (kb - (qrow0 + r32) + 256 + 4 * hi);
-#pragma unroll
-            for (int r = 0; r < 16; ++r) { p0[r] += lp[(r & 3) + 8 * (r >> 2)]; p1[r] += lp[32 + (r & 3) + 8 * (r >> 2)]; }
-        }
-        float rm;
-        { float a = MX3(p0[0], p0[1], p1[0]), c = MX3(p0[2], p0[3], p1[1]); a = MX3(a, p1[2], p1[3]);
-#pragma unroll
-          for (int r = 4; r < 16; r += 4) { a = MX3(a, p0[r], p0[r + 1]); c = MX3(c, p0[r + 2], p0[r + 3]); a = MX3(a, p1[r], p1[r + 1]); c = MX3(c, p1[r + 2], p1[r + 3]); }
-          rm = swap_max(__builtin_fmaxf(a, c)); }
-        const bool first = (t == kt0);
-        if (first || __any(rm > THR)) {
-            const float dl = first ? rm : __builtin_fmaxf(rm, 0.f);
-            mhat += dl;
-#pragma unroll
-            for (int r = 0; r < 16; ++r) { p0[r] -= dl; p1[r] -= dl; }
-            if (!first) { const float f = __builtin_amdgcn_exp2f(-dl); l *= f;
-#pragma unroll
-                for (int d = 0; d < NDV; ++d)
-#pragma unroll
-                    for (int r = 0; r < 16; ++r) o[d][r] *= f; }
-        }
-        float sacc = 0.f;
-#pragma unroll
-        for (int r = 0; r < 16; ++r) { p0[r] = __builtin_amdgcn_exp2f(p0[r]); p1[r] = __builtin_amdgcn_exp2f(p1[r]); sacc += p0[r] + p1[r]; }
-        l += sacc;
-        u32x4 pw[4];
-        pw[0] = (u32x4){cvtpk(p0[0], p0[1]), cvtpk(p0[2], p0[3]), cvtpk(p0[4], p0[5]), cvtpk(p0[6], p0[7])};
-        pw[1] = (u32x4){cvtpk(p0[8], p0[9]), cvtpk(p0[10], p0[11]), cvtpk(p0[12], p0[13]), cvtpk(p0[14], p0[15])};
-        pw[2] = (u32x4){cvtpk(p1[0], p1[1]), cvtpk(p1[2], p1[3]), cvtpk(p1[4], p1[5]), cvtpk(p1[6], p1[7])};
-        pw[3] = (u32x4){cvtpk(p1[8], p1[9]), cvtpk(p1[10], p1[11]), cvtpk(p1[12], p1[13]), cvtpk(p1[14], p1[15])};
-        {
-            ALAS const unsigned char* vp = lds + bo + vfo;
-            s16x4 va[8], vb[8];
+    u32x4 pw[4];
+#define ATT_QK(P0, P1, t, so) do { const int kb_ = (t) * 64; float cf_ = 0.f; \
+        if (ISB) { if (kb_ - qrow0 - 31 >= 91) cf_ = lut[256 + 128]; else if (kb_ + 63 - qrow0 <= -91) cf_ = lut[256 - 128]; } \
+        const float c0_ = cf_ - mhat; f32x16 ci_; _Pragma("unroll") for (int r = 0; r < 16; ++r) ci_[r] = c0_; \
+        ALAS const unsigned char* kp = lds + (so) + kfo; \
+        P0 = __builtin_amdgcn_mfma_f32_32x32x16_bf16(*(ALAS const bf16x8*)(kp), qr[0], ci_, 0, 0, 0); \
+        P1 = __builtin_amdgcn_mfma_f32_32x32x16_bf16(*(ALAS const bf16x8*)(kp + 512), qr[0], ci_, 0, 0, 0); \
+        _Pragma("unroll") for (int d0 = 1; d0 < 4; ++d0) { \
+            P0 = __builtin_amdgcn_mfma_f32_32x32x16_bf16(*(ALAS const bf16x8*)(kp + d0 * 2048), qr[d0], P0, 0, 0, 0); \
+            P1 = __builtin_amdgcn_mfma_f32_32x32x16_bf16(*(ALAS const bf16x8*)(kp + d0 * 2048 + 512), qr[d0], P1, 0, 0, 0); } } while (0)
+#define ATT_DECIDE(P0, P1, t, first) do { const int kb_ = (t) * 64; \
+        if (!ISB || !((kb_ - qrow0 - 31 >= 91) || (kb_ + 63 - qrow0 <= -91))) { \
+            ALAS const float* lp = lut + (kb_ - (qrow0 + r32) + 256 + 4 * hi); \
+            _Pragma("unroll") for (int r = 0; r < 16; ++r) { P0[r] += lp[(r & 3) + 8 * (r >> 2)]; P1[r] += lp[32 + (r & 3) + 8 * (r >> 2)]; } } \
+        float rm_; { float a = MX3(P0[0], P0[1], P1[0]), c = MX3(P0[2], P0[3], P1[1]); a = MX3(a, P1[2], P1[3]); \
+            _Pragma("unroll") for (int r = 4; r < 16; r += 4) { a = MX3(a, P0[r], P0[r + 1]); c = MX3(c, P0[r + 2], P0[r + 3]); a = MX3(a, P1[r], P1[r + 1]); c = MX3(c, P1[r + 2], P1[r + 3]); } \
+            rm_ = swap_max(__builtin_fmaxf(a, c)); } \
+        if ((first) || __any(rm_ > THR)) { const float dl = (first) ? rm_ : __builtin_fmaxf(rm_, 0.f); mhat += dl; \
+            _Pragma("unroll") for (int r = 0; r < 16; ++r) { P0[r] -= dl; P1[r] -= dl; } \
+            if (!(first)) { const float f = __builtin_amdgcn_exp2f(-dl); l *= f; \
+                _Pragma("unroll") for (int d = 0; d < NDV; ++d) _Pragma("unroll") for (int r = 0; r < 16; ++r) o[d][r] *= f; } } } while (0)
+#define ATT_FINISH(P0, P1) do { float sacc = 0.f; \
+        _Pragma("unroll") for (int r = 0; r < 16; ++r) { P0[r] = __builtin_amdgcn_exp2f(P0[r]); P1[r] = __builtin_amdgcn_exp2f(P1[r]); sacc += P0[r] + P1[r]; } \
+        l += sacc; \
+        pw[0] = (u32x4){cvtpk(P0[0], P0[1]), cvtpk(P0[2], P0[3]), cvtpk(P0[4], P0[5]), cvtpk(P0[6], P0[7])}; \
+        pw[1] = (u32x4){cvtpk(P0[8], P0[9]), cvtpk(P0[10], P0[11]), cvtpk(P0[12], P0[13]), cvtpk(P0[14], P0[15])}; \
+        pw[2] = (u32x4){cvtpk(P1[0], P1[1]), cvtpk(P1[2], P1[3]), cvtpk(P1[4], P1[5]), cvtpk(P1[6], P1[7])}; \
+        pw[3] = (u32x4){cvtpk(P1[8], P1[9]), cvtpk(P1[10], P1[11]), cvtpk(P1[12], P1[13]), cvtpk(P1[14], P1[15])}; } while (0)
 #define ATT_LDV(dst, d) do { _Pragma("unroll") for (int ks = 0; ks < 4; ++ks) { dst[2 * ks] = vtr(vp + (d) * 4096 + ks * 1024); dst[2 * ks + 1] = vtr(vp + (d) * 4096 + ks * 1024 + 512); } } while (0)
 #define ATT_VF(src, ks) (bf16x8){src[2 * (ks)][0], src[2 * (ks)][1], src[2 * (ks)][2], src[2 * (ks)][3], src[2 * (ks) + 1][0], src[2 * (ks) + 1][1], src[2 * (ks) + 1][2], src[2 * (ks) + 1][3]}
-#define ATT_PV(src, d) do { _Pragma("unroll") for (int ks = 0; ks < 4; ++ks) o[d] = __builtin_amdgcn_mfma_f32_32x32x16_bf16(ATT_VF(src, ks), __builtin_bit_cast(bf16x8, pw[ks]), o[d], 0, 0, 0); } while (0)
-#define ATT_SB() __builtin_amdgcn_sched_barrier(0)
-            ATT_LDV(va, 0); ATT_SB();
-            ATT_LDV(vb, 1); ATT_SB();
-            ATT_PV(va, 0); ATT_SB();
-            if (NDV == 4) {
-                ATT_LDV(va, 2); ATT_SB();
-                ATT_PV(vb, 1); ATT_SB();
-                ATT_LDV(vb, 3); ATT_SB();
-                ATT_PV(va, 2); ATT_SB();
-                ATT_PV(vb, 3);
-            } else {
-                ATT_PV(vb, 1);
-            }
+#define ATT_PVD(src, d) do { __builtin_amdgcn_s_setprio(1); _Pragma("unroll") for (int ks = 0; ks < 4; ++ks) o[d] = __builtin_amdgcn_mfma_f32_32x32x16_bf16(ATT_VF(src, ks), __builtin_bit_cast(bf16x8, pw[ks]), o[d], 0, 0, 0); __builtin_amdgcn_s_setprio(0); } while (0)
+#define ATT_PV(so) do { ALAS const unsigned char* vp = lds + (so) + vfo; s16x4 va[8], vb[8]; \
+        ATT_LDV(va, 0); ATT_LDV(vb, 1); ATT_SB(); ATT_PVD(va, 0); ATT_SB(); \
+        if (NDV == 4) { ATT_LDV(va, 2); ATT_SB(); ATT_PVD(vb, 1); ATT_SB(); ATT_LDV(vb, 3); ATT_SB(); ATT_PVD(va, 2); ATT_SB(); ATT_PVD(vb, 3); } \
+        else { ATT_PVD(vb, 1); } } while (0)
+#define ATT_SLOT(i) (ISB ? (((i) % 3) * BUF) : ((i) * BUF))
+#define ATT_STEP(i, PC0, PC1, PP0, PP1) do { \
+        if (ISB) { asm volatile("s_waitcnt vmcnt(0)" ::: "memory"); __syncthreads(); if ((i) + 1 < nt) ATT_ISSUE(ATT_SLOT((i) + 1)); } \
+        ATT_QK(PC0, PC1, kt0 + (i), ATT_SLOT(i)); ATT_SB(); \
+        ATT_FINISH(PP0, PP1); ATT_SB(); \
+        ATT_PV(ATT_SLOT((i) - 1)); ATT_SB(); \
+        ATT_DECIDE(PC0, PC1, kt0 + (i), false); ATT_SB(); } while (0)
+    f32x16 pA0, pA1, pB0, pB1;
+    if (ISB) { ATT_ISSUE(0); asm volatile("s_waitcnt vmcnt(0)" ::: "memory"); __syncthreads(); if (nt > 1) ATT_ISSUE(BUF); }
+    else {
+#pragma unroll 1
+        for (int i = 0; i < nt; ++i) ATT_ISSUE(i * BUF);
+        asm volatile("s_waitcnt vmcnt(0)" ::: "memory"); __syncthreads();
+    }
+    ATT_QK(pA0, pA1, kt0, 0); ATT_SB();
+    ATT_DECIDE(pA0, pA1, kt0, true); ATT_SB();
+    int i = 1;
+#pragma unroll 1
+    for (; i + 1 < nt; i += 2) {
+        ATT_STEP(i, pB0, pB1, pA0, pA1);
+        ATT_STEP(i + 1, pA0, pA1, pB0, pB1);
+    }
+    if (i < nt) {
+        ATT_STEP(i, pB0, pB1, pA0, pA1);
+        ATT_FINISH(pB0, pB1); ATT_SB(); ATT_PV(ATT_SLOT(nt - 1));
+    } else {
+        ATT_FINISH(pA0, pA1); ATT_SB(); ATT_PV(ATT_SLOT(nt - 1));
+    }
+#undef ATT_ISSUE
+#undef ATT_SB
+#undef ATT_QK
+#undef ATT_DECIDE
+#undef ATT_FINISH
+#undef ATT_PV
 #undef ATT_LDV
 #undef ATT_VF
-#undef ATT_PV
-#undef ATT_SB
-        }
-    }
-#undef ATT_ISSUE
+#undef ATT_PVD
+#undef ATT_SLOT
+#undef ATT_STEP
     l = swap_add(l);
-    if (!ISB) l += __builtin_amdgcn_exp2f(sinkp[head] * LOG2E - mhat);
+    if (!ISB) l += __builtin_amdgcn_exp2f(sink2 - mhat);
     const float inv = 1.0f / l;
     bf16* orow = odry ? odry + (rowbase + qrow0 + r32) * D + (ISB ? (512 + head * 128) : (head * 64)) : zg + (rowbase + qrow0 + r32) * ZG + (ISB ? (C_QB + head * 128) : (C_QA + head * 64));
     if (ISB) {
@@ -982,16 +1014,18 @@
             }
         } else if (p == 1 && (MK_ONLY & 2)) {
             pg8::SchedStd S; S.init(xb, D, wl + WL_IN, D, T, ZG, G, (int)blockIdx.x);
-            pg8::EpiIn E{zg, ss1, args.in[3] + l * 64, args.in[4] + l * 64, args.in[6] + l * 64, args.in[7] + l * 64, args.in[15] + l * GW};
+            S.fix = (rep == 0 && MK_VAR == 8) ? 1 : 0;
+            pg8::EpiIn E{zg, ss1, args.in[3] + l * 64, args.in[4] + l * 64, args.in[6] + l * 64, args.in[7] + l * 64, args.in[15] + l * GW, (args.pad >> 25) & 1};
             pg8::gemm_phase<pg8::EpiIn, pg8::SchedStd, true, true>(lds + RING_OFF, D, D, S, E);
         } else if (p == 2 && (MK_ONLY & 4)) {
             const float lam_init = 0.8f - 0.6f * __expf(-0.3f * (float)l);
             int ln = threadIdx.x; asm volatile("" : "+v"(ln)); ln &= 63;
             const float d1 = wave_sum(args.in[8][l * 64 + ln] * args.in[9][l * 64 + ln]), d2 = wave_sum(args.in[10][l * 64 + ln] * args.in[11][l * 64 + ln]);
             const float lam = __expf(d1) - __expf(d2) + lam_init;
+            att::attn_tables(lds, lutg, args.in[12] + l * 128, 1.0f - lam_init);
             const int dsel = args.pad >> 16;
             if (rep == 1 || dsel != 2)
-            for (int ui = vcu; ui < 512; ui += G) { const int bh = ui >> 4, qb = ui & 15; if (rep == 0) att::attn_unit<true, MK_VAR>(lds, zg, lutg, bh >> 2, bh & 3, qb * 128, nullptr, lam, 1.0f - lam_init, args.in[12] + l * 128, mix);
+            for (int ui = vcu; ui < 512; ui += G) { const int bh = ui >> 4, qb = ui & 15; if (rep == 0 && MK_VAR == 7 && (vcu & 1)) {} else if (rep == 0) att::attn_unit<true, (MK_VAR == 7 ? 0 : MK_VAR)>(lds, zg, lutg, bh >> 2, bh & 3, qb * 128, nullptr, lam, 1.0f - lam_init, args.in[12] + l * 128, mix);
                 else att::attn_unit<true, 0>(lds, zg, lutg, bh >> 2, bh & 3, qb * 128, nullptr, lam, 1.0f - lam_init, args.in[12] + l * 128, nullptr); }
             if (rep == 1 || dsel != 1)
             for (int ui = vcu; ui < 512; ui += G) { const int bk = ui >> 5, qb = ui & 31; att::attn_unit<false>(lds, zg, lutg, bk >> 1, bk & 1, qb * 64, args.in[5] + l * HA, 0.f, 0.f, nullptr, rep == 0 ? mix : nullptr); }
@@ -1005,7 +1039,7 @@
             pg8::gemm_phase<pg8::EpiRes, pg8::SchedStd, true, true>(lds + RING_OFF, D, D, S, E);
         } else if (p == 5 && (MK_ONLY & 32)) {
             pg8::SchedStd S; S.init(xb, D, wl + WL_UP, D, T, FF2, G, (int)blockIdx.x);
-            pg8::EpiUp E{abuf, ss2, args.in[21] + (size_t)l * 3 * FF2, args.in[22] + (size_t)l * FF2, yb};
+            pg8::EpiUp E{abuf, ss2, args.in[21] + (size_t)l * 3 * FF2, args.in[22] + (size_t)l * FF2, yb, (args.pad >> 24) & 1};
             pg8::gemm_phase<pg8::EpiUp, pg8::SchedStd, true, true>(lds + RING_OFF, D, D, S, E);
         } else if (MK_ONLY & 64) {
             pg8::SchedDown S; S.b.init(abuf, FF, wl + WL_DN, FF, T, D, G, (int)blockIdx.x); S.yb = (args.pad & 1) ? nullptr : yb; S.cw = args.in[21] + (size_t)l * 3 * FF2; S.cb = args.in[22] + (size_t)l * FF2; S.a = abuf;
@@ -1046,7 +1080,7 @@
 #define MK_DUP 0
 #endif
 #define MK_DSEL 0
-    if (MK_MODE == 0x7f) { a.pad = (MK_DUP << 8) | (MK_DSEL << 16); MK_RUN(0, mk::N_PHASES); return; }
+    if (MK_MODE == 0x7f) { a.pad = (MK_DUP << 8) | (MK_DSEL << 16) | (MK_EDUP << 24); MK_RUN(0, mk::N_PHASES); return; }
     MK_RUN(0, 1);
     for (int l = 0; l < L; ++l) {
         const float lam_init = 0.8f - 0.6f * expf(-0.3f * (float)l);
```

Measured after the change: 3.257 ms. No clear change (-0.5%).
